# Performance work log

Hardware: AMD Instinct MI355X
Metric: run time of the kernel (lower is better)

## Reference

```python
"""One inference step (prompt group + sample group) of a 2-layer hybrid decoder trunk.

Each layer: RMSNorm -> ONE combined input projection whose columns are split into two
parallel head groups that read the same normalised input:
  group A: sliding-window (WINDOW=128) grouped-query softmax attention with learned
           per-head attention sinks and partial rotary (first quarter of head dims,
           theta=500000), computed over banded query blocks;
  group B: HGRN2 gated linear recurrence with state expansion (per-layer learned lower
           bound on the forget gate, outer-product state, output gate), chunkwise form;
concatenated over groups -> ONE output projection -> residual add; then RMSNorm ->
squared-ReLU MLP -> residual add. One final RMSNorm.

Inputs:
  x_prompt   (BATCH, SEQ, D_MODEL)           positions 0..SEQ-1
  x_sample   (DEC_BATCH, DEC_SEQ, D_MODEL)   positions PAST_LEN..PAST_LEN+DEC_SEQ-1
  cache_k    (DEPTH, DEC_BATCH, WINDOW, ATT_KV_HEADS, HEAD_DIM)  rotated keys of positions PAST_LEN-WINDOW..PAST_LEN-1
  cache_v    (DEPTH, DEC_BATCH, WINDOW, ATT_KV_HEADS, HEAD_DIM)
  state_hgrn (DEPTH, DEC_BATCH, HG_HEADS, HG_DK, HG_DV)          HGRN2 state after PAST_LEN tokens
  weights (stacked over DEPTH).
Output tuple:
  (y_prompt (BATCH, SEQ, D_MODEL),
   y_sample (DEC_BATCH, DEC_SEQ, D_MODEL),
   new_cache_k_prompt (DEPTH, BATCH, WINDOW, ATT_KV_HEADS, HEAD_DIM),
   new_cache_v_prompt (DEPTH, BATCH, WINDOW, ATT_KV_HEADS, HEAD_DIM),
   new_state_prompt   (DEPTH, BATCH, HG_HEADS, HG_DK, HG_DV),
   new_cache_k_sample (DEPTH, DEC_BATCH, WINDOW, ATT_KV_HEADS, HEAD_DIM),
   new_cache_v_sample (DEPTH, DEC_BATCH, WINDOW, ATT_KV_HEADS, HEAD_DIM),
   new_state_sample   (DEPTH, DEC_BATCH, HG_HEADS, HG_DK, HG_DV))
"""
import jax, jax.numpy as jnp
from jax import lax

D_MODEL = 1024
BATCH = 4
SEQ = 4096
DEPTH = 2
DEC_BATCH = 128
DEC_SEQ = 4
PAST_LEN = 16384

ATT_HEADS = 8
ATT_KV_HEADS = 2
HEAD_DIM = 64
GROUP = ATT_HEADS // ATT_KV_HEADS
ATT_WIDTH = ATT_HEADS * HEAD_DIM
KV_WIDTH = ATT_KV_HEADS * HEAD_DIM
WINDOW = 128
Q_BLOCK = 128
ROT_DIM = HEAD_DIM // 4
ROPE_THETA = 500000.0
HG_HEADS = 4
HG_DK = 128
HG_DV = 128
HG_KEY_WIDTH = HG_HEADS * HG_DK
HG_VAL_WIDTH = HG_HEADS * HG_DV
HG_CHUNK = 32
MIX_WIDTH = ATT_WIDTH + HG_VAL_WIDTH
IN_WIDTH = ATT_WIDTH + 2 * KV_WIDTH + 2 * HG_KEY_WIDTH + 2 * HG_VAL_WIDTH
D_FF = 4 * D_MODEL
EPS = 1e-6


def rms_norm(x, g):
    xf = x.astype(jnp.float32)
    y = xf * lax.rsqrt(jnp.mean(xf * xf, axis=-1, keepdims=True) + EPS)
    return (y * g.astype(jnp.float32)).astype(x.dtype)


def partial_rotary(x, pos):
    half = ROT_DIM // 2
    inv_freq = jnp.power(ROPE_THETA, -jnp.arange(half, dtype=jnp.float32) * (2.0 / ROT_DIM))
    ang = pos.astype(jnp.float32)[:, None] * inv_freq[None, :]
    cos = jnp.cos(ang)[None, :, None, :]
    sin = jnp.sin(ang)[None, :, None, :]
    xf = x.astype(jnp.float32)
    x1 = xf[..., :half]
    x2 = xf[..., half:ROT_DIM]
    out = jnp.concatenate([x1 * cos - x2 * sin, x2 * cos + x1 * sin, xf[..., ROT_DIM:]], axis=-1)
    return out.astype(x.dtype)


def window_attention(q, k_full, v_full, n_prefix_valid, sinks):
    B, L = q.shape[0], q.shape[1]
    qb = min(Q_BLOCK, L)
    n_blk = L // qb
    span = qb + WINDOW
    key_idx = jnp.arange(n_blk)[:, None] * qb + jnp.arange(span)[None, :]
    kb = k_full[:, key_idx]
    vb = v_full[:, key_idx]
    qg = q.reshape(B, n_blk, qb, ATT_KV_HEADS, GROUP, HEAD_DIM)
    scores = jnp.einsum('bnqkgd,bnskd->bnkgqs', qg, kb,
                        preferred_element_type=jnp.float32) * (HEAD_DIM ** -0.5)
    q_idx = WINDOW + jnp.arange(n_blk)[:, None] * qb + jnp.arange(qb)[None, :]
    dist = q_idx[:, :, None] - key_idx[:, None, :]
    allowed = (dist >= 0) & (dist <= WINDOW) & (key_idx[:, None, :] >= WINDOW - n_prefix_valid)
    scores = jnp.where(allowed[None, :, None, None, :, :], scores, -jnp.inf)
    sink = sinks.astype(jnp.float32).reshape(ATT_KV_HEADS, GROUP)[None, None, :, :, None, None]
    m = jnp.maximum(jnp.max(scores, axis=-1, keepdims=True), sink)
    p = jnp.exp(scores - m)
    denom = jnp.sum(p, axis=-1, keepdims=True) + jnp.exp(sink - m)
    out = jnp.einsum('bnkgqs,bnskd->bnqkgd', (p / denom).astype(v_full.dtype), vb)
    return out.reshape(B, L, ATT_WIDTH)


def hgrn2_recurrence(q, k, v, log_f, s0):
    B, L = q.shape[0], q.shape[1]
    c = min(HG_CHUNK, L)
    n = -(-L // c)
    pad = n * c - L

    def prep(a):
        a = jnp.pad(a.astype(jnp.float32), ((0, 0), (0, pad), (0, 0), (0, 0)))
        return a.reshape(B, n, c, HG_HEADS, a.shape[-1]).transpose(1, 0, 3, 2, 4)

    qc, kc, vc, gc = prep(q), prep(k), prep(v), prep(log_f)
    causal = jnp.tril(jnp.ones((c, c), dtype=bool))

    def step(S, inp):
        qi, ki, vi, gi = inp
        b = jnp.cumsum(gi, axis=2)
        o_inter = jnp.einsum('bhtd,bhde->bhte', qi * jnp.exp(b), S)
        diff = b[:, :, :, None, :] - b[:, :, None, :, :]
        decay = jnp.exp(jnp.where(causal[None, None, :, :, None], diff, -jnp.inf))
        a = jnp.einsum('bhtd,bhsd,bhtsd->bhts', qi, ki, decay)
        o = o_inter + jnp.einsum('bhts,bhse->bhte', a, vi)
        b_last = b[:, :, -1:, :]
        S_new = jnp.exp(b_last[:, :, 0, :, None]) * S + \
            jnp.einsum('bhsd,bhse->bhde', ki * jnp.exp(b_last - b), vi)
        return S_new, o

    S_fin, o = lax.scan(step, s0.astype(jnp.float32), (qc, kc, vc, gc))
    o = o.transpose(1, 0, 3, 2, 4).reshape(B, n * c, HG_HEADS, HG_DV)[:, :L]
    return o, S_fin


def mixer(h, k_prefix, v_prefix, s0, pos0, n_prefix_valid, w_in_l, sinks_l, lb_l, out_norm_l):
    B, L, _ = h.shape
    proj = jnp.einsum('bld,de->ble', h, w_in_l)
    widths = [ATT_WIDTH, KV_WIDTH, KV_WIDTH, HG_KEY_WIDTH, HG_KEY_WIDTH, HG_VAL_WIDTH]
    splits = []
    acc = 0
    for wd in widths:
        acc += wd
        splits.append(acc)
    q_a, k_a, v_a, q_h, f_h, i_h, g_h = jnp.split(proj, splits, axis=-1)

    pos = pos0 + jnp.arange(L, dtype=jnp.int32)
    q_a = partial_rotary(q_a.reshape(B, L, ATT_HEADS, HEAD_DIM), pos)
    k_a = partial_rotary(k_a.reshape(B, L, ATT_KV_HEADS, HEAD_DIM), pos)
    v_a = v_a.reshape(B, L, ATT_KV_HEADS, HEAD_DIM)
    k_full = jnp.concatenate([k_prefix.astype(k_a.dtype), k_a], axis=1)
    v_full = jnp.concatenate([v_prefix.astype(v_a.dtype), v_a], axis=1)
    att_out = window_attention(q_a, k_full, v_full, n_prefix_valid, sinks_l)
    new_k = k_full[:, -WINDOW:]
    new_v = v_full[:, -WINDOW:]

    z = f_h.astype(jnp.float32).reshape(B, L, HG_HEADS, HG_DK)
    lb = lb_l.reshape(HG_HEADS, HG_DK)
    log_f = jnp.logaddexp(jnp.log(lb), jnp.log1p(-lb) + jax.nn.log_sigmoid(z))
    k_in = (1.0 - lb) * jax.nn.sigmoid(-z)
    q_in = jax.nn.silu(q_h.astype(jnp.float32)).reshape(B, L, HG_HEADS, HG_DK)
    v_in = i_h.reshape(B, L, HG_HEADS, HG_DV)
    o, S_fin = hgrn2_recurrence(q_in, k_in, v_in, log_f, s0)
    gate = jax.nn.silu(g_h.astype(jnp.float32)).reshape(B, L, HG_HEADS, HG_DV)
    hg_out = (rms_norm(o, out_norm_l) * gate).reshape(B, L, HG_VAL_WIDTH)

    mix = jnp.concatenate([att_out.astype(h.dtype), hg_out.astype(h.dtype)], axis=-1)
    return mix, new_k, new_v, S_fin.astype(s0.dtype)


def trunk(x, k_bufs, v_bufs, states, pos0, n_prefix_valid, attn_norm, w_in, att_sinks,
          lower_bounds, hgrn_out_norm, w_o, mlp_norm, w_up, w_down, final_norm):
    new_ks, new_vs, new_ss = [], [], []
    for l in range(DEPTH):
        h = rms_norm(x, attn_norm[l])
        mix, nk, nv, ns = mixer(h, k_bufs[l], v_bufs[l], states[l], pos0, n_prefix_valid,
                                w_in[l], att_sinks[l], lower_bounds[l], hgrn_out_norm[l])
        x = x + jnp.einsum('ble,ed->bld', mix, w_o[l])
        h = rms_norm(x, mlp_norm[l])
        u = jnp.square(jax.nn.relu(jnp.einsum('bld,df->blf', h, w_up[l])))
        x = x + jnp.einsum('blf,fd->bld', u, w_down[l])
        new_ks.append(nk)
        new_vs.append(nv)
        new_ss.append(ns)
    return rms_norm(x, final_norm), jnp.stack(new_ks), jnp.stack(new_vs), jnp.stack(new_ss)


def setup_inputs(seed: int = 0) -> dict:
    key = jax.random.key(seed)
    ks = jax.random.split(key, 16)
    f32 = jnp.float32
    nrm = lambda k, shape: jax.random.normal(k, shape, dtype=f32)
    return {
        'x_prompt': nrm(ks[0], (BATCH, SEQ, D_MODEL)),
        'x_sample': nrm(ks[1], (DEC_BATCH, DEC_SEQ, D_MODEL)),
        'cache_k': nrm(ks[2], (DEPTH, DEC_BATCH, WINDOW, ATT_KV_HEADS, HEAD_DIM)),
        'cache_v': nrm(ks[3], (DEPTH, DEC_BATCH, WINDOW, ATT_KV_HEADS, HEAD_DIM)),
        'state_hgrn': 0.3 * nrm(ks[4], (DEPTH, DEC_BATCH, HG_HEADS, HG_DK, HG_DV)),
        'attn_norm': 1.0 + 0.02 * nrm(ks[5], (DEPTH, D_MODEL)),
        'w_in': nrm(ks[6], (DEPTH, D_MODEL, IN_WIDTH)) * D_MODEL ** -0.5,
        'att_sinks': 0.5 * nrm(ks[7], (DEPTH, ATT_HEADS)),
        'hgrn_lower_bounds': 0.1 * nrm(ks[8], (DEPTH, HG_KEY_WIDTH)),
        'hgrn_out_norm': 1.0 + 0.02 * nrm(ks[9], (DEPTH, HG_DV)),
        'w_o': nrm(ks[10], (DEPTH, MIX_WIDTH, D_MODEL)) * MIX_WIDTH ** -0.5,
        'mlp_norm': 1.0 + 0.02 * nrm(ks[11], (DEPTH, D_MODEL)),
        'w_up': nrm(ks[12], (DEPTH, D_MODEL, D_FF)) * D_MODEL ** -0.5,
        'w_down': nrm(ks[13], (DEPTH, D_FF, D_MODEL)) * D_FF ** -0.5,
        'final_norm': 1.0 + 0.02 * nrm(ks[14], (D_MODEL,)),
    }


def reference(x_prompt, x_sample, cache_k, cache_v, state_hgrn, attn_norm, w_in, att_sinks,
              hgrn_lower_bounds, hgrn_out_norm, w_o, mlp_norm, w_up, w_down, final_norm):
    p = jax.nn.softmax(hgrn_lower_bounds.astype(jnp.float32), axis=0)
    lower_bounds = jnp.maximum(jnp.cumsum(p, axis=0) - p[0:1], 0.0)
    weights = (attn_norm, w_in, att_sinks, lower_bounds, hgrn_out_norm, w_o, mlp_norm, w_up, w_down, final_norm)

    zero_kv = jnp.zeros((DEPTH, BATCH, WINDOW, ATT_KV_HEADS, HEAD_DIM), dtype=x_prompt.dtype)
    zero_s = jnp.zeros((DEPTH, BATCH, HG_HEADS, HG_DK, HG_DV), dtype=state_hgrn.dtype)
    y_prompt, nk_p, nv_p, ns_p = trunk(x_prompt, zero_kv, zero_kv, zero_s, 0, 0, *weights)

    y_sample, nk_s, nv_s, ns_s = trunk(x_sample, cache_k, cache_v, state_hgrn, PAST_LEN,
                                       min(WINDOW, PAST_LEN), *weights)
    return (y_prompt, y_sample, nk_p, nv_p, ns_p, nk_s, nv_s, ns_s)
```

## Files before the change

### kernel.hip

```cpp
#include <hip/hip_runtime.h>
#include <cstdio>
#include <cstdint>
#include <cmath>

namespace pg8 {
#define PG8_LAS __attribute__((address_space(3)))
typedef unsigned short bf16_t;
typedef short bf16x8 __attribute__((ext_vector_type(8)));
typedef float f32x4 __attribute__((ext_vector_type(4)));
typedef unsigned u32x4 __attribute__((ext_vector_type(4)));
typedef unsigned u32x2 __attribute__((ext_vector_type(2)));
constexpr int BM = 256, BK = 64, HALF = 128, HTB = HALF * BK * 2, STAGE_BYTES = 8 * HTB, NXCD = 8, WGM = 4;

__host__ __device__ __forceinline__ int lds_byte(int r, int c) { const int st = (r >> 4) * 2 + (c >> 5), rr = r & 15, cc = c & 31, ob = rr * 64 + cc * 2; return st * 1024 + (ob ^ (((ob >> 9) & 1) << 5)); }
__host__ __device__ __forceinline__ void stage_rc(int b, int& R, int& C) { const int st = b / 1024, sb = b % 1024, swz = sb ^ (((sb >> 9) & 1) << 5); R = (st >> 1) * 16 + swz / 64; C = (st & 1) * 32 + (swz % 64) / 2; }
__host__ __device__ __forceinline__ int perm32(int rho) { const int n = rho >> 4, i = rho & 15; return 8 * (i >> 2) + 4 * n + (i & 3); }

struct Unit { int pm, pn; };
struct Gemm { const bf16_t* A; const bf16_t* Bt; int M, N, K; };

struct StaticOrder {
    int nM, nN, nwg, G, c, nMm, nwgm;
    __host__ __device__ void init(int M, int N, int G_, int c_) { nM = M / BM; nN = N / BM; nwg = nM * nN; G = G_; c = c_; nMm = nM & ~7; nwgm = nMm * nN; }
    __host__ __device__ bool next(int i, Unit& u) const {
        const long L = (long)i * G + c; if (L >= nwg) return false;
        if (L >= nwgm) { const int s = (int)L - nwgm; u.pm = nMm + s / nN; u.pn = s % nN; return true; }
        int wgid = (int)L; { const int q = nwgm / NXCD, r = nwgm % NXCD, xcd = wgid % NXCD, off = wgid / NXCD; wgid = (xcd < r ? xcd * (q + 1) : r * (q + 1) + (xcd - r) * q) + off; }
        const int nig = WGM * nN, gid = wgid / nig, fm = gid * WGM, gsz = (nMm - fm) < WGM ? (nMm - fm) : WGM;
        u.pm = fm + ((wgid % nig) % gsz); u.pn = (wgid % nig) / gsz; return true;
    }
    __device__ __forceinline__ void a_ready(const Unit&) const {}
    __device__ __forceinline__ void done(const Unit&) const {}
};

__device__ __forceinline__ unsigned cvt_pk_bf16(float lo, float hi) { unsigned r; asm volatile("v_cvt_pk_bf16_f32 %0, %1, %2" : "=v"(r) : "v"(lo), "v"(hi)); return r; }

constexpr int NTOK_P = 16384, PW = 2816;
constexpr float RMS_EPS = 1e-6f;
constexpr float QSCALE = 0.125f * 1.4426950408889634f;

__device__ __forceinline__ void row_rstd8(const float* ssq, int row0, int fq, float (&rs)[8]) {
    f32x4 p[8];
#pragma unroll
    for (int i = 0; i < 8; ++i) p[i] = *(const f32x4*)(ssq + (size_t)(row0 + (i >> 2) * HALF + (i & 3) * 16) * 16 + 4 * fq);
#pragma unroll
    for (int i = 0; i < 8; ++i) { float s = (p[i][0] + p[i][1]) + (p[i][2] + p[i][3]); s += __shfl_xor(s, 16); s += __shfl_xor(s, 32); rs[i] = __builtin_amdgcn_rsqf(s * (1.0f / 1024.0f) + RMS_EPS); }
}

struct EpiIn {
    static constexpr bool PERM = true, AFTER_DRAIN = false;
    __device__ __forceinline__ bool perm() const { return true; }
    bf16_t* P; const float* ssq; const float* rot; const float* lb;
    float* nk_p; float* nv_p; float* nk_s; float* nv_s;
    __device__ __forceinline__ void row_part(const f32x4& a00, const f32x4& a01, const f32x4& a10, const f32x4& a11, int row, int pn, int type, bool rotw, int colw, int fq, const float r) const {
        f32x4 cs[4];
        if (rotw) { const int pidx = row < NTOK_P ? (row & 4095) : 4096 + ((row - NTOK_P) & 3);
#pragma unroll
            for (int i = 0; i < 4; ++i) cs[i] = *(const f32x4*)(rot + (size_t)pidx * 16 + 4 * i); }
#pragma unroll
        for (int bj = 0; bj < 2; ++bj) {
            float v[8];
#pragma unroll
            for (int e = 0; e < 4; ++e) { v[e] = (bj == 0 ? a00[e] : a10[e]) * r; v[4 + e] = (bj == 0 ? a01[e] : a11[e]) * r; }
            const int col = pn * BM + bj * HALF + colw;
            if (type == 0 || (type == 1 && bj == 0)) {
                if (rotw) {
#pragma unroll
                    for (int e = 0; e < 8; ++e) { const float pr = __shfl_xor(v[e], 16); const float c = cs[e >> 1][(e & 1) * 2], s = cs[e >> 1][(e & 1) * 2 + 1];
                        const float rr = (fq == 0) ? (v[e] * c - pr * s) : (v[e] * c + pr * s); v[e] = (fq < 2) ? rr : v[e]; }
                }
                if (type == 0) {
#pragma unroll
                    for (int e = 0; e < 8; ++e) v[e] *= QSCALE;
                }
            } else if (type == 2) {
#pragma unroll
                for (int e = 0; e < 8; ++e) v[e] = v[e] * __builtin_amdgcn_rcpf(1.0f + __builtin_amdgcn_exp2f(-1.4426950408889634f * v[e]));
            } else if (type == 3) {
                const f32x4 l0 = *(const f32x4*)(lb + (col - 1280)), l1 = *(const f32x4*)(lb + (col - 1280) + 4);
#pragma unroll
                for (int e = 0; e < 8; ++e) { const float lbv = e < 4 ? l0[e & 3] : l1[e & 3]; const float z = fmaxf(v[e], -80.f);
                    const float sg = __builtin_amdgcn_rcpf(1.0f + __builtin_amdgcn_exp2f(-1.4426950408889634f * z));
                    v[e] = __builtin_amdgcn_logf(lbv + (1.0f - lbv) * sg); }
            }
            u32x4 w; w.x = cvt_pk_bf16(v[0], v[1]); w.y = cvt_pk_bf16(v[2], v[3]); w.z = cvt_pk_bf16(v[4], v[5]); w.w = cvt_pk_bf16(v[6], v[7]);
            *(u32x4*)(P + (size_t)row * PW + col) = w;
            if (type == 1) {
                bool inc; float* dst;
                if (row < NTOK_P) { const int t = row & 4095, b = row >> 12; inc = t >= 3968; dst = (bj == 0 ? nk_p : nv_p) + ((size_t)(b * 128 + (t - 3968)) * 128 + colw); }
                else { const int r2 = row - NTOK_P, sb = r2 >> 2, i = r2 & 3; inc = true; dst = (bj == 0 ? nk_s : nv_s) + ((size_t)(sb * 128 + 124 + i) * 128 + colw); }
                if (inc) { *(f32x4*)dst = (f32x4){v[0], v[1], v[2], v[3]}; *(f32x4*)(dst + 4) = (f32x4){v[4], v[5], v[6], v[7]}; }
            }
        }
        asm volatile("" ::: "memory");
    }
    __device__ __forceinline__ void operator()(const f32x4 (&acc)[2][2][4][2], const Unit& u, int wr, int wc, int fr, int fq) const {
        const int pn = u.pn, row0 = u.pm * BM + wr * 64 + fr, colw = wc * 32 + 8 * fq;
        int type;
        if (pn < 2) type = 0; else if (pn == 2) type = 1; else if (pn < 5) type = 2; else if (pn < 7) type = 3; else if (pn < 9) type = 4; else type = 2;
        const bool rotw = ((wc & 1) == 0) && (type <= 1);
        float rs[8]; row_rstd8(ssq, row0, fq, rs);
#define EPIIN_ROW(ai, m) row_part(acc[ai][0][m][0], acc[ai][0][m][1], acc[ai][1][m][0], acc[ai][1][m][1], row0 + (ai) * HALF + (m) * 16, pn, type, rotw, colw, fq, rs[(ai) * 4 + (m)])
        EPIIN_ROW(0, 0); EPIIN_ROW(0, 1); EPIIN_ROW(0, 2); EPIIN_ROW(0, 3); EPIIN_ROW(1, 0); EPIIN_ROW(1, 1); EPIIN_ROW(1, 2); EPIIN_ROW(1, 3);
#undef EPIIN_ROW
    }
};
struct EpiUp {
    static constexpr bool PERM = true, AFTER_DRAIN = false;
    __device__ __forceinline__ bool perm() const { return true; }
    bf16_t* O; int ldc; const float* ssq;
    __device__ __forceinline__ void operator()(const f32x4 (&acc)[2][2][4][2], const Unit& u, int wr, int wc, int fr, int fq) const {
        const int row0 = u.pm * BM + wr * 64 + fr, col0 = u.pn * BM + wc * 32 + 8 * fq;
        float rs[8]; row_rstd8(ssq, row0, fq, rs);
#pragma unroll
        for (int ai = 0; ai < 2; ++ai)
#pragma unroll
            for (int m = 0; m < 4; ++m) { bf16_t* rowp = O + (size_t)(row0 + ai * HALF + m * 16) * ldc + col0; const float r = rs[ai * 4 + m];
#pragma unroll
                for (int bj = 0; bj < 2; ++bj) { f32x4 v0 = acc[ai][bj][m][0] * r, v1 = acc[ai][bj][m][1] * r;
#pragma unroll
                    for (int e = 0; e < 4; ++e) { const float a = fmaxf(v0[e], 0.f), b = fmaxf(v1[e], 0.f); v0[e] = a * a; v1[e] = b * b; }
                    u32x4 w; w.x = cvt_pk_bf16(v0[0], v0[1]); w.y = cvt_pk_bf16(v0[2], v0[3]); w.z = cvt_pk_bf16(v1[0], v1[1]); w.w = cvt_pk_bf16(v1[2], v1[3]);
                    *(u32x4*)(rowp + bj * HALF) = w; } }
    }
};
struct EpiRes {
    static constexpr bool PERM = true, AFTER_DRAIN = false;
    __device__ __forceinline__ bool perm() const { return true; }
    bf16_t* xb; float* ssq;
    __device__ __forceinline__ void init(f32x4 (&acc)[2][2][4][2], const Unit& u, int wr, int wc, int fr, int fq) const {
        const int row0 = u.pm * BM + wr * 64 + fr, col0 = u.pn * BM + wc * 32 + 8 * fq;
#pragma unroll
        for (int ai = 0; ai < 2; ++ai)
#pragma unroll
            for (int m = 0; m < 4; ++m)
#pragma unroll
                for (int bj = 0; bj < 2; ++bj) { const u32x4 w = *(const u32x4*)(xb + (size_t)(row0 + ai * HALF + m * 16) * 1024 + col0 + bj * HALF);
                    acc[ai][bj][m][0] = (f32x4){__builtin_bit_cast(float, w.x << 16), __builtin_bit_cast(float, w.x & 0xffff0000u), __builtin_bit_cast(float, w.y << 16), __builtin_bit_cast(float, w.y & 0xffff0000u)};
                    acc[ai][bj][m][1] = (f32x4){__builtin_bit_cast(float, w.z << 16), __builtin_bit_cast(float, w.z & 0xffff0000u), __builtin_bit_cast(float, w.w << 16), __builtin_bit_cast(float, w.w & 0xffff0000u)}; }
    }
    __device__ __forceinline__ void operator()(const f32x4 (&acc)[2][2][4][2], const Unit& u, int wr, int wc, int fr, int fq) const {
        const int row0 = u.pm * BM + wr * 64 + fr, col0 = u.pn * BM + wc * 32 + 8 * fq;
#pragma unroll
        for (int ai = 0; ai < 2; ++ai)
#pragma unroll
            for (int m = 0; m < 4; ++m) {
                const int row = row0 + ai * HALF + m * 16; float ss = 0.f;
#pragma unroll
                for (int bj = 0; bj < 2; ++bj) {
                    const f32x4 x0 = acc[ai][bj][m][0], x1 = acc[ai][bj][m][1];
                    ss += ((x0[0] * x0[0] + x0[1] * x0[1]) + (x0[2] * x0[2] + x0[3] * x0[3])) + ((x1[0] * x1[0] + x1[1] * x1[1]) + (x1[2] * x1[2] + x1[3] * x1[3]));
                    u32x4 w; w.x = cvt_pk_bf16(x0[0], x0[1]); w.y = cvt_pk_bf16(x0[2], x0[3]); w.z = cvt_pk_bf16(x1[0], x1[1]); w.w = cvt_pk_bf16(x1[2], x1[3]);
                    *(u32x4*)(xb + (size_t)row * 1024 + col0 + bj * HALF) = w;
                }
                ss += __shfl_xor(ss, 16); ss += __shfl_xor(ss, 32);
                if (fq == 0) ssq[(size_t)row * 16 + u.pn * 4 + wc] = ss;
            }
    }
};
struct EpiAny {
    static constexpr bool AFTER_DRAIN = false;
    int kind, l;
    unsigned char* ws; float* out; const float* x_p; const float* x_s;
    size_t o_rot, o_lb, o_ssq, ssq_stride, o_proj, o_xb, o_u;
    size_t f_nkp, f_nvp, f_nks, f_nvs;
    __device__ __forceinline__ bool perm() const { return true; }
    __device__ __forceinline__ void init(f32x4 (&acc)[2][2][4][2], const Unit& u, int wr, int wc, int fr, int fq) const {
        if (kind >= 2) { EpiRes E{(bf16_t*)(ws + o_xb), nullptr}; E.init(acc, u, wr, wc, fr, fq); }
        else {
#pragma unroll
            for (int a = 0; a < 2; ++a)
#pragma unroll
                for (int b = 0; b < 2; ++b)
#pragma unroll
                    for (int m = 0; m < 4; ++m)
#pragma unroll
                        for (int n = 0; n < 2; ++n) acc[a][b][m][n] = (f32x4){0.f, 0.f, 0.f, 0.f};
        }
    }
    __device__ __forceinline__ void operator()(const f32x4 (&acc)[2][2][4][2], const Unit& u, int wr, int wc, int fr, int fq) const {
        if (kind == 0) { EpiIn E{(bf16_t*)(ws + o_proj), (const float*)(ws + o_ssq + (size_t)(2 * l) * ssq_stride), (const float*)(ws + o_rot), (const float*)(ws + o_lb) + l * 512,
                                 out + f_nkp + (size_t)l * 65536, out + f_nvp + (size_t)l * 65536, out + f_nks + (size_t)l * 2097152, out + f_nvs + (size_t)l * 2097152}; E(acc, u, wr, wc, fr, fq); }
        else if (kind == 1) { EpiUp E{(bf16_t*)(ws + o_u), 4096, (const float*)(ws + o_ssq + (size_t)(2 * l + 1) * ssq_stride)}; E(acc, u, wr, wc, fr, fq); }
        else { EpiRes E{(bf16_t*)(ws + o_xb), (float*)(ws + o_ssq + (size_t)(2 * l + (kind == 2 ? 1 : 2)) * ssq_stride)}; E(acc, u, wr, wc, fr, fq); }
    }
};

template <class Epi, class Sched, bool ALIGN_EPI = false, bool SP2 = false>
__device__ __forceinline__ void gemm_phase(PG8_LAS unsigned char* lds, const Gemm g, const Sched& S, const Epi& E, const int tid) {
    const int wid = __builtin_amdgcn_readfirstlane(tid >> 6), lane = tid & 63, wr = wid >> 2, wc = wid & 3, fr = lane & 15, fq = lane >> 4;
    const int K = g.K, nt = K / BK;
    unsigned voffA[2], voffB[2];
#pragma unroll
    for (int i = 0; i < 2; ++i) { int R, C; stage_rc(tid * 16 + i * 8192, R, C); const int Rb = E.perm() ? ((R & ~31) + perm32(R & 31)) : R;
        voffA[i] = (unsigned)(R * K + C) * 2u; voffB[i] = (unsigned)(Rb * K + C) * 2u; }
    const size_t kstep = (size_t)(BK * 2);
    const size_t hstep = (size_t)HALF * K * 2;
    const size_t tstep = 2 * hstep;
    const unsigned ldsw = (unsigned)wid * 1024u;
    const int aoff = lds_byte(wr * 64 + fr, fq * 8), boff = lds_byte(wc * 32 + fr, fq * 8);
#define PG8_SA(b, h) (((b) * 2 + (h)) * HTB)
#define PG8_SB(b, h) ((4 + (b) * 2 + (h)) * HTB)
#define PG8_STAGE(bufoff, gbase, voff) do { _Pragma("unroll") for (int _i = 0; _i < 2; ++_i) \
        __builtin_amdgcn_global_load_lds((const unsigned*)((const char*)(gbase) + (voff)[_i]), (PG8_LAS unsigned*)(lds + (bufoff) + ldsw + _i * 8192), 16, 0, 0); } while (0)
#define PG8_LDA(dst, b, h) do { _Pragma("unroll") for (int m = 0; m < 4; ++m) _Pragma("unroll") for (int k = 0; k < 2; ++k) dst[m][k] = *(const PG8_LAS bf16x8*)(lds + PG8_SA(b, h) + aoff + m * 2048 + k * 1024); } while (0)
#define PG8_LDB(dst, b, h) do { _Pragma("unroll") for (int n = 0; n < 2; ++n) _Pragma("unroll") for (int k = 0; k < 2; ++k) dst[n][k] = *(const PG8_LAS bf16x8*)(lds + PG8_SB(b, h) + boff + n * 2048 + k * 1024); } while (0)
#define PG8_MMA(ai, bj, At, Bt) do { __builtin_amdgcn_s_setprio(1); _Pragma("unroll") for (int m = 0; m < 4; ++m) _Pragma("unroll") for (int n = 0; n < 2; ++n) _Pragma("unroll") for (int k = 0; k < 2; ++k) \
        acc[ai][bj][m][n] = __builtin_amdgcn_mfma_f32_16x16x32_bf16(Bt[n][k], At[m][k], acc[ai][bj][m][n], 0, 0, 0); __builtin_amdgcn_s_setprio(0); } while (0)
#define PG8_WAIT_V(n) asm volatile("s_waitcnt vmcnt(" #n ")" ::: "memory")
#define PG8_WAIT_L(n) asm volatile("s_waitcnt lgkmcnt(" #n ")" ::: "memory")
#define PG8_BAR __builtin_amdgcn_s_barrier()
#define PG8_SCHED __builtin_amdgcn_sched_barrier(0)
    Unit cur, nxt; int ui = 0;
    if (!S.next(0, cur)) return;
    f32x4 acc[2][2][4][2];
    bf16x8 At[4][2], B0[2][2], B1[2][2];
    const char* cA = (const char*)g.A + (size_t)cur.pm * tstep; const char* cB = (const char*)g.Bt + (size_t)cur.pn * tstep;
    S.a_ready(cur);
    E.init(acc, cur, wr, wc, fr, fq);
    if constexpr (SP2) {
        PG8_STAGE(PG8_SB(0, 0), cB, voffB); PG8_STAGE(PG8_SB(0, 1), cB + hstep, voffB); PG8_STAGE(PG8_SA(0, 0), cA, voffA); PG8_STAGE(PG8_SA(0, 1), cA + hstep, voffA);
        if (wr == 1) PG8_BAR;
        PG8_WAIT_V(2); PG8_BAR;
        PG8_STAGE(PG8_SB(1, 0), cB + kstep, voffB); PG8_STAGE(PG8_SA(1, 0), cA + kstep, voffA); PG8_STAGE(PG8_SB(1, 1), cB + hstep + kstep, voffB);
        PG8_WAIT_V(6); PG8_BAR;
    } else {
        PG8_STAGE(PG8_SB(0, 0), cB, voffB); PG8_STAGE(PG8_SA(0, 0), cA, voffA); PG8_STAGE(PG8_SB(0, 1), cB + hstep, voffB); PG8_STAGE(PG8_SA(0, 1), cA + hstep, voffA);
        if (wr == 1) PG8_BAR;
        PG8_WAIT_V(4); PG8_BAR;
        PG8_STAGE(PG8_SB(1, 0), cB + kstep, voffB); PG8_STAGE(PG8_SA(1, 0), cA + kstep, voffA); PG8_STAGE(PG8_SB(1, 1), cB + hstep + kstep, voffB);
        PG8_WAIT_V(6); PG8_BAR;
    }
#pragma unroll
    for (int a = 0; a < 2; ++a)
#pragma unroll
        for (int b = 0; b < 2; ++b)
#pragma unroll
            for (int m = 0; m < 4; ++m) asm volatile("" : "+v"(acc[a][b][m][0]), "+v"(acc[a][b][m][1]));
    for (;;) {
        const bool has_next = S.next(ui + 1, nxt);
        const char* nA = has_next ? (const char*)g.A + (size_t)nxt.pm * tstep : cA; const char* nB = has_next ? (const char*)g.Bt + (size_t)nxt.pn * tstep : cB;
        for (int t = 0; t < nt; t += 2) {
            const bool last = (t == nt - 2);
            const char* a1 = cA + (size_t)(t + 1) * kstep;
            const char* a2 = last ? nA : cA + (size_t)(t + 2) * kstep; const char* b2 = last ? nB : cB + (size_t)(t + 2) * kstep;
            const char* a3 = a2 + kstep; const char* b3 = b2 + kstep;
            if (last && has_next) S.a_ready(nxt);
            if constexpr (SP2) {
            PG8_LDB(B0, 0, 0); PG8_LDB(B1, 0, 1); PG8_SCHED; PG8_LDA(At, 0, 0); PG8_STAGE(PG8_SA(1, 1), a1 + hstep, voffA);
            PG8_WAIT_V(8); PG8_WAIT_L(0); PG8_BAR; PG8_MMA(0, 0, At, B0); PG8_MMA(0, 1, At, B1); PG8_BAR; PG8_SCHED;
            PG8_LDA(At, 0, 1); PG8_STAGE(PG8_SB(0, 0), b2, voffB); PG8_STAGE(PG8_SB(0, 1), b2 + hstep, voffB); PG8_STAGE(PG8_SA(0, 0), a2, voffA);
            PG8_WAIT_V(8); PG8_WAIT_L(0); PG8_BAR; PG8_MMA(1, 0, At, B0); PG8_MMA(1, 1, At, B1); PG8_BAR; PG8_SCHED;
            PG8_LDB(B0, 1, 0); PG8_LDB(B1, 1, 1); PG8_SCHED; PG8_LDA(At, 1, 0); PG8_STAGE(PG8_SA(0, 1), a2 + hstep, voffA);
            PG8_WAIT_V(8); PG8_WAIT_L(0); PG8_BAR; PG8_MMA(0, 0, At, B0); PG8_MMA(0, 1, At, B1); PG8_BAR; PG8_SCHED;
            PG8_LDA(At, 1, 1); PG8_STAGE(PG8_SB(1, 0), b3, voffB); PG8_STAGE(PG8_SB(1, 1), b3 + hstep, voffB); PG8_STAGE(PG8_SA(1, 0), a3, voffA);
            PG8_WAIT_V(8); PG8_WAIT_L(0); PG8_BAR; PG8_MMA(1, 0, At, B0); PG8_MMA(1, 1, At, B1); PG8_BAR; PG8_SCHED;
            } else {
            PG8_LDB(B0, 0, 0); PG8_SCHED; PG8_LDA(At, 0, 0); PG8_STAGE(PG8_SA(1, 1), a1 + hstep, voffA);
            PG8_WAIT_L(8); PG8_BAR; PG8_WAIT_L(0); PG8_MMA(0, 0, At, B0); PG8_BAR; PG8_SCHED;
            PG8_LDB(B1, 0, 1); PG8_STAGE(PG8_SB(0, 0), b2, voffB);
            PG8_BAR; PG8_WAIT_L(0); PG8_MMA(0, 1, At, B1); PG8_BAR;
            PG8_LDA(At, 0, 1); PG8_STAGE(PG8_SA(0, 0), a2, voffA);
            PG8_BAR; PG8_WAIT_L(0); PG8_MMA(1, 0, At, B0); PG8_BAR; PG8_SCHED;
            PG8_STAGE(PG8_SB(0, 1), b2 + hstep, voffB);
            PG8_WAIT_V(6); PG8_BAR; PG8_MMA(1, 1, At, B1); PG8_BAR;
            PG8_LDB(B0, 1, 0); PG8_SCHED; PG8_LDA(At, 1, 0); PG8_STAGE(PG8_SA(0, 1), a2 + hstep, voffA);
            PG8_WAIT_L(8); PG8_BAR; PG8_WAIT_L(0); PG8_MMA(0, 0, At, B0); PG8_BAR; PG8_SCHED;
            PG8_LDB(B1, 1, 1); PG8_STAGE(PG8_SB(1, 0), b3, voffB);
            PG8_BAR; PG8_WAIT_L(0); PG8_MMA(0, 1, At, B1); PG8_BAR;
            PG8_LDA(At, 1, 1); PG8_STAGE(PG8_SA(1, 0), a3, voffA);
            PG8_BAR; PG8_WAIT_L(0); PG8_MMA(1, 0, At, B0); PG8_BAR; PG8_SCHED;
            PG8_STAGE(PG8_SB(1, 1), b3 + hstep, voffB);
            PG8_WAIT_V(6); PG8_BAR; PG8_MMA(1, 1, At, B1); PG8_BAR;
            }
        }
        if constexpr (ALIGN_EPI) { if (wr == 0) PG8_BAR; }
        if constexpr (!Epi::AFTER_DRAIN) { E(acc, cur, wr, wc, fr, fq); S.done(cur); }
        if (!has_next) break;
        E.init(acc, nxt, wr, wc, fr, fq);
        cur = nxt; cA = nA; cB = nB; ++ui;
        if constexpr (ALIGN_EPI) { if (wr == 1) PG8_BAR; }
    }
    PG8_WAIT_V(0);
    if constexpr (!ALIGN_EPI) { if (wr == 0) PG8_BAR; }
    PG8_BAR;
#undef PG8_SA
#undef PG8_SB
#undef PG8_STAGE
#undef PG8_LDA
#undef PG8_LDB
#undef PG8_MMA
#undef PG8_WAIT_V
#undef PG8_WAIT_L
#undef PG8_BAR
#undef PG8_SCHED
}
}

constexpr int NWAVES = 8;
#ifndef REP_PRO
#define REP_PRO 1
#endif
#ifndef REP_ATT
#define REP_ATT 1
#endif
#ifndef REP_P1
#define REP_P1 1
#endif
#ifndef REP_P2
#define REP_P2 1
#endif
#ifndef REP_SMP
#define REP_SMP 1
#endif
#ifndef REP_GIN
#define REP_GIN 1
#endif
#ifndef REP_GUP
#define REP_GUP 1
#endif
#ifndef REP_SG
#define REP_SG 1
#endif
constexpr int D = 1024, SEQ = 4096, NB = 4, NTP = NB * SEQ, DB = 128, DS = 4, NTS = DB * DS, M = NTP + NTS;
constexpr int DEPTH = 2, PASTLEN = 16384, WIN = 128;
constexpr int INW = 2816, FF = 4096;
constexpr int C_QA = 0, C_KA = 512, C_VA = 640, C_QH = 768, C_FH = 1280, C_IH = 1792, C_GH = 2304;
constexpr float EPS = 1e-6f;
constexpr float LOG2E = 1.4426950408889634f;
constexpr int NPOS = 4100;
constexpr size_t OFF_Y = 0, OFF_NKP = (size_t)M * D, OFF_NVP = OFF_NKP + 131072, OFF_NSP = OFF_NVP + 131072, OFF_NKS = OFF_NSP + 524288,
                 OFF_NVS = OFF_NKS + 4194304, OFF_NSS = OFF_NVS + 4194304, OUT_TOTAL = OFF_NSS + 16777216;
constexpr size_t MiB = 1u << 20;
constexpr size_t WS_CTL = 0, CTL_ZERO_BYTES = 64 * 1024;
constexpr size_t WS_ROT = 1 * MiB;
constexpr size_t WS_LB = 1 * MiB + 512 * 1024;
constexpr size_t WS_SSQ = 2 * MiB, SSQ_STRIDE = 1310720;
constexpr size_t WS_WIN = 10 * MiB, WS_WO = 21 * MiB, WS_WUP = 25 * MiB, WS_WDN = 41 * MiB;
constexpr size_t WS_XB = 57 * MiB;
constexpr size_t WS_HG = 90 * MiB;
constexpr size_t WS_BIG = 107 * MiB;
constexpr size_t WS_PROJ = WS_BIG, WS_MIX = 198 * MiB, WS_U = WS_BIG, WS_MIXS = 239 * MiB, WS_END = 240 * MiB;
static_assert(WS_SSQ + 5 * SSQ_STRIDE <= WS_WIN && WS_PROJ + (size_t)M * INW * 2 <= WS_MIX && WS_MIX + (size_t)M * D * 2 <= WS_MIXS && WS_U + (size_t)M * FF * 2 <= WS_MIXS && WS_MIXS + (size_t)NTS * D * 2 <= WS_END, "ws map");
static_assert(WS_WIN + (size_t)DEPTH * INW * D * 2 <= WS_WO && WS_XB + (size_t)M * D * 2 <= WS_HG, "ws map 2");

constexpr int RING_OFF = 0, RING_BYTES = 131072, LDSCTL_OFF = RING_BYTES, MISC_OFF = LDSCTL_OFF + 320, LDS_BYTES = 147456;

#define GAS __attribute__((address_space(1)))
#define LAS __attribute__((address_space(3)))
typedef unsigned short bf16;
typedef unsigned v4u __attribute__((ext_vector_type(4)));
typedef float f32x4 __attribute__((ext_vector_type(4)));
typedef GAS unsigned gu32;
#define RLX_AGENT __ATOMIC_RELAXED, __HIP_MEMORY_SCOPE_AGENT
#define LDS_WAIT() asm volatile("s_waitcnt lgkmcnt(0)" ::: "memory")
#define WG_BAR() do { asm volatile("s_waitcnt lgkmcnt(0)" ::: "memory"); __builtin_amdgcn_s_barrier(); asm volatile("" ::: "memory"); } while (0)
__device__ __forceinline__ unsigned f2bf(float f) { unsigned u = __builtin_bit_cast(unsigned, f); return (u + 0x7fffu + ((u >> 16) & 1u)) >> 16; }
__device__ __forceinline__ unsigned pk2(float lo, float hi) { return f2bf(lo) | (f2bf(hi) << 16); }
__device__ __forceinline__ unsigned pkb(float lo, float hi) { return pg8::cvt_pk_bf16(lo, hi); }
__device__ __forceinline__ unsigned pkb1(float v) { return pg8::cvt_pk_bf16(v, v); }
__device__ __forceinline__ float bf2f(bf16 v) { return __builtin_bit_cast(float, (unsigned)v << 16); }
__device__ __forceinline__ float wave_sum(float v) {
#pragma unroll
    for (int o = 1; o < 64; o <<= 1) v += __shfl_xor(v, o);
    return v;
}
__device__ __forceinline__ float wave_max(float v) {
#pragma unroll
    for (int o = 1; o < 64; o <<= 1) v = fmaxf(v, __shfl_xor(v, o));
    return v;
}

#define XB_TMO      128
#define XB_XCNT(j)  (256  + 64 * (j))
#define XB_XSUB(j)  (1280 + 64 * (j))
#define XB_XGEN(j)  (2304 + 64 * (j))
#define XB_TOP      3328
#define XB_TOPGEN   3392
#define XCD_BAR_WORDS 3456
#define XB_SPIN_CAP (1u << 18)
__device__ __forceinline__ unsigned xb_ld(unsigned* p)              { return __hip_atomic_load(p, __ATOMIC_RELAXED, __HIP_MEMORY_SCOPE_AGENT); }
__device__ __forceinline__ unsigned xb_add(unsigned* p, unsigned v) { return __hip_atomic_fetch_add(p, v, __ATOMIC_RELAXED, __HIP_MEMORY_SCOPE_AGENT); }
__device__ __forceinline__ unsigned xb_xcc_id() { return (unsigned)__builtin_amdgcn_s_getreg((3 << 11) | 20) & 0xFu; }
#define XB_SPIN(cond, bar) do { unsigned _sp = 0; while (cond) { __builtin_amdgcn_s_sleep(1); \
    if ((++_sp & 255u) == 0u) { if (xb_ld(&(bar)[XB_TMO])) break; if (_sp > XB_SPIN_CAP) { atomicAdd(&(bar)[XB_TMO], 1u); break; } } } } while (0)
struct XcdBarrier { unsigned* bar; unsigned x; volatile LAS unsigned* st; };
__device__ __forceinline__ XcdBarrier xcd_barrier_post(unsigned* bar, volatile LAS unsigned* st) {
    XcdBarrier b; b.bar = bar; b.x = xb_xcc_id(); b.st = st;
    if (threadIdx.x == 0) (void)xb_add(&bar[XB_XCNT(b.x)], 1u);
    return b;
}
__device__ __forceinline__ void xcd_barrier_complete(unsigned* bar, unsigned x, unsigned& nloc, unsigned& nx) {
    const unsigned G = gridDim.x * gridDim.y * gridDim.z;
    unsigned sum, cnt, mine, sp = 0u;
    for (;;) {
        sum = 0u; cnt = 0u; mine = 0u;
#pragma unroll
        for (unsigned j = 0; j < 16; ++j) { const unsigned c = xb_ld(&bar[XB_XCNT(j)]); sum += c; cnt += (c > 0u) ? 1u : 0u; mine = (j == x) ? c : mine; }
        if (sum == G) break;
        __builtin_amdgcn_s_sleep(1);
        if ((++sp & 255u) == 0u) { if (xb_ld(&bar[XB_TMO])) break; if (sp > XB_SPIN_CAP) { atomicAdd(&bar[XB_TMO], 1u); break; } }
    }
    nloc = mine > 0u ? mine : 1u; nx = cnt > 0u ? cnt : 1u;
}
__device__ __forceinline__ void xcd_arrive(const XcdBarrier& b) {
    asm volatile("s_waitcnt vmcnt(0)" ::: "memory");
    __syncthreads();
    if (threadIdx.x == 0) {
        unsigned* bar = b.bar;
        __builtin_amdgcn_s_waitcnt(0);
        unsigned nloc = b.st[0], nx = b.st[1];
        if (nloc == 0u) { xcd_barrier_complete(bar, b.x, nloc, nx); b.st[0] = nloc; b.st[1] = nx; }
        const unsigned old = xb_add(&bar[XB_XSUB(b.x)], 1u);
        const unsigned gen = old / nloc;
        if (old + 1u == (gen + 1u) * nloc) {
            __builtin_amdgcn_fence(__ATOMIC_RELEASE, "agent");
            asm volatile("s_waitcnt vmcnt(0)" ::: "memory");
            const unsigned og = xb_add(&bar[XB_TOP], 1u);
            const unsigned tg = og / nx;
            if (og + 1u == (tg + 1u) * nx) xb_add(&bar[XB_TOPGEN], 1u);
            (void)tg;
        }
        b.st[3] = gen;
    }
}
__device__ __forceinline__ void xcd_wait(const XcdBarrier& b) {
    if (threadIdx.x == 0) {
        unsigned* bar = b.bar;
        const unsigned tok = b.st[3];
        XB_SPIN(xb_ld(&bar[XB_TOPGEN]) == tok, bar);
        __builtin_amdgcn_fence(__ATOMIC_ACQUIRE, "agent");
        asm volatile("s_waitcnt vmcnt(0)" ::: "memory");
    }
    __syncthreads();
}
__device__ __forceinline__ void xcd_barrier(const XcdBarrier& b) { xcd_arrive(b); xcd_wait(b); }
constexpr int CW_BAR = 4096;

struct Args {
    const float* in[15]; float* out; unsigned char* ws;
    double invf[8];
    int ph_lo, ph_hi;
};

__device__ __forceinline__ void p0_transpose_item(const float* W, int K, int N, bf16* WT, const float* g, LAS float* scr, int item, int lane) {
    const int nblk = N / 32, kb = item / nblk, nb = item % nblk, k0 = 64 * kb, n0 = 32 * nb;
    float wv[32];
#pragma unroll
    for (int i = 0; i < 32; ++i) wv[i] = W[(size_t)(k0 + 2 * i + (lane >> 5)) * N + n0 + (lane & 31)];
#pragma unroll
    for (int i = 0; i < 32; ++i) { const int kk = 2 * i + (lane >> 5); const float gs = g ? g[k0 + kk] : 1.0f; scr[kk * 33 + (lane & 31)] = wv[i] * gs; }
    LDS_WAIT(); asm volatile("" ::: "memory");
    const int c = lane & 7;
#pragma unroll
    for (int j = 0; j < 4; ++j) { const int n = (lane >> 3) + 8 * j; const LAS float* s = scr + (8 * c) * 33 + n;
        v4u o; o.x = pg8::cvt_pk_bf16(s[0 * 33], s[1 * 33]); o.y = pg8::cvt_pk_bf16(s[2 * 33], s[3 * 33]); o.z = pg8::cvt_pk_bf16(s[4 * 33], s[5 * 33]); o.w = pg8::cvt_pk_bf16(s[6 * 33], s[7 * 33]);
        *(GAS v4u*)(WT + (size_t)(n0 + n) * K + k0 + 8 * c) = o; }
    LDS_WAIT(); asm volatile("" ::: "memory");
}

constexpr int I_IN = (D / 64) * (INW / 32), I_O = (D / 64) * (D / 32), I_UP = (D / 64) * (FF / 32), I_DN = (FF / 64) * (D / 32), PER_L = I_IN + I_O + I_UP + I_DN;
__device__ __forceinline__ void convert_weights(const Args& a, LAS unsigned char* lds, int gw, int NGW, int lo, int hi, int i0, int i1, int wave, int lane) {
    unsigned char* ws = a.ws;
    LAS float* scr = (LAS float*)(lds + RING_OFF + wave * 16384);
    for (int i = i0; i < i1; ++i) {
        const int it = lo + gw + i * NGW; if (it >= hi) break;
        const int l = it / PER_L; int r = it % PER_L;
        if (r < I_IN) { p0_transpose_item(a.in[6] + (size_t)l * D * INW, D, INW, (bf16*)(ws + WS_WIN) + (size_t)l * INW * D, a.in[5] + l * D, scr, r, lane); continue; } r -= I_IN;
        if (r < I_O)  { p0_transpose_item(a.in[10] + (size_t)l * D * D, D, D, (bf16*)(ws + WS_WO) + (size_t)l * D * D, nullptr, scr, r, lane); continue; } r -= I_O;
        if (r < I_UP) { p0_transpose_item(a.in[12] + (size_t)l * D * FF, D, FF, (bf16*)(ws + WS_WUP) + (size_t)l * FF * D, a.in[11] + l * D, scr, r, lane); continue; } r -= I_UP;
        p0_transpose_item(a.in[13] + (size_t)l * FF * D, FF, D, (bf16*)(ws + WS_WDN) + (size_t)l * D * FF, nullptr, scr, r, lane);
    }
}
__device__ __forceinline__ void copy_caches(const Args& a, int gt, int NGT, int i0, int i1) {
    constexpr int PER = 3968, TOTAL = DEPTH * DB * 2 * PER;
    for (int it = i0; it < i1; ++it) {
        const int b0 = gt + it * 8 * NGT; if (b0 >= TOTAL) break;
        f32x4 t[8];
#pragma unroll
        for (int u = 0; u < 8; ++u) { const int i = b0 + u * NGT; if (i < TOTAL) { const int slab = i / PER, w = i % PER, kv = slab & 1, ls = slab >> 1;
            t[u] = *((const GAS f32x4*)((kv ? a.in[3] : a.in[2]) + ((size_t)ls * 128 + 4) * 128) + w); } }
#pragma unroll
        for (int u = 0; u < 8; ++u) { const int i = b0 + u * NGT; if (i < TOTAL) { const int slab = i / PER, w = i % PER, kv = slab & 1, ls = slab >> 1;
            *((GAS f32x4*)(a.out + (kv ? OFF_NVS : OFF_NKS) + (size_t)ls * 128 * 128) + w) = t[u]; } }
    }
}
constexpr int CACHE_ITERS = 2;

__device__ __forceinline__ void phase_prologue(const Args& a, LAS unsigned char* lds, int vcu, int G, int wave, int lane, int tid) {
    unsigned char* ws = a.ws;
    const int gw = vcu * NWAVES + wave, NGW = G * NWAVES;
    convert_weights(a, lds, gw, NGW, 0, I_IN, 0, (I_IN + NGW - 1) / NGW, wave, lane);
    for (int m0 = gw; m0 < M; m0 += 2 * NGW) {
        f32x4 v[2][4];
#pragma unroll
        for (int u = 0; u < 2; ++u) { const int m = m0 + u * NGW; if (m < M) {
            const float* xrow = (m < NTP) ? a.in[0] + (size_t)m * D : a.in[1] + (size_t)(m - NTP) * D;
            const GAS f32x4* xr = (const GAS f32x4*)xrow + lane;
#pragma unroll
            for (int j = 0; j < 4; ++j) v[u][j] = xr[64 * j]; } }
#pragma unroll
        for (int u = 0; u < 2; ++u) { const int m = m0 + u * NGW; if (m < M) {
            float s = 0.f;
#pragma unroll
            for (int j = 0; j < 4; ++j) s += (v[u][j].x * v[u][j].x + v[u][j].y * v[u][j].y) + (v[u][j].z * v[u][j].z + v[u][j].w * v[u][j].w);
            s = wave_sum(s);
            GAS unsigned long long* o8 = (GAS unsigned long long*)((bf16*)(ws + WS_XB) + (size_t)m * D) + lane;
#pragma unroll
            for (int j = 0; j < 4; ++j) o8[64 * j] = (unsigned long long)pg8::cvt_pk_bf16(v[u][j].x, v[u][j].y) | ((unsigned long long)pg8::cvt_pk_bf16(v[u][j].z, v[u][j].w) << 32);
            if (lane < 16) ((float*)(ws + WS_SSQ))[(size_t)m * 16 + lane] = (lane == 0) ? s : 0.f; } }
    }
    const int gt = vcu * (NWAVES * 64) + tid, NGT = G * NWAVES * 64;
    for (int i = gt; i < NPOS * 8; i += NGT) {
        const int p = i >> 3, j = i & 7; const int pos = p < 4096 ? p : PASTLEN + (p - 4096);
        const double rev = (double)pos * a.invf[j] * 0.15915494309189535; const float fr = (float)(rev - rint(rev));
        float* rt = (float*)(ws + WS_ROT) + (size_t)i * 2; rt[0] = __builtin_amdgcn_cosf(fr); rt[1] = __builtin_amdgcn_sinf(fr);
    }
    for (int i = gt; i < 512; i += NGT) {
        const float a0 = a.in[8][i], a1 = a.in[8][512 + i], mx = fmaxf(a0, a1), e0 = expf(a0 - mx), e1 = expf(a1 - mx), p0 = e0 / (e0 + e1), p1 = e1 / (e0 + e1);
        float* lbp = (float*)(ws + WS_LB); lbp[i] = fmaxf(p0 - p0, 0.f); lbp[512 + i] = fmaxf((p0 + p1) - p0, 0.f);
    }
}

__device__ __forceinline__ void phase_final_norm(const Args& a, int vcu, int G, int wave, int lane) {
    const int gw = vcu * NWAVES + wave, NGW = G * NWAVES;
    const GAS f32x4* gp = (const GAS f32x4*)a.in[14] + lane;
    f32x4 g[4];
#pragma unroll
    for (int j = 0; j < 4; ++j) g[j] = gp[64 * j];
    for (int m = gw; m < M; m += NGW) {
        const GAS pg8::u32x2* xr = (const GAS pg8::u32x2*)((const bf16*)(a.ws + WS_XB) + (size_t)m * D) + lane;
        GAS f32x4* yr = (GAS f32x4*)(a.out + (size_t)m * D) + lane;
        f32x4 v[4]; float s = 0.f;
#pragma unroll
        for (int j = 0; j < 4; ++j) { const pg8::u32x2 w = xr[64 * j];
            v[j] = (f32x4){__builtin_bit_cast(float, w.x << 16), __builtin_bit_cast(float, w.x & 0xffff0000u), __builtin_bit_cast(float, w.y << 16), __builtin_bit_cast(float, w.y & 0xffff0000u)};
            s += (v[j].x * v[j].x + v[j].y * v[j].y) + (v[j].z * v[j].z + v[j].w * v[j].w); }
        const float rstd = __builtin_amdgcn_rsqf(wave_sum(s) * (1.0f / D) + EPS);
#pragma unroll
        for (int j = 0; j < 4; ++j) yr[64 * j] = v[j] * rstd * g[j];
    }
}

namespace att {
typedef short bf16x8 __attribute__((ext_vector_type(8)));
typedef short s16x4 __attribute__((ext_vector_type(4)));
typedef float f32x16 __attribute__((ext_vector_type(16)));
constexpr int QP = 528, KP = 144, VP = 192, Q_OFF = 0, K_OFF = 64 * QP, V_OFF = K_OFF + 192 * KP, O_OFF = V_OFF + 192 * VP, LDS_NEED = O_OFF + 8 * 4096;
static_assert(LDS_NEED <= RING_BYTES, "attention LDS map");
__device__ __forceinline__ s16x4 tr16(LAS const unsigned char* p) { return __builtin_bit_cast(s16x4, __builtin_amdgcn_ds_read_tr16_b64_v4i16((LAS s16x4*)p)); }
__device__ __forceinline__ v4u pack8(const f32x4 a, const f32x4 b) { v4u r; r.x = pkb(a[0], a[1]); r.y = pkb(a[2], a[3]); r.z = pkb(b[0], b[1]); r.w = pkb(b[2], b[3]); return r; }
#define U_PROMPT(un) ((un) < 512)
#define U_KVH(un) ((un) & 1)
#define U_Q0(un) ((((un) >> 1) & 63) * 64)
#define U_B(un) ((un) >> 7)
#define U_SB(un) (((un) - 512) >> 1)
__device__ __forceinline__ void load_unit(const int un, const bf16* PROJ, const int tid, v4u (&pf)[6], v4u (&pq)[4]) {
    const int kvh = U_KVH(un);
    if (U_PROMPT(un)) {
        const int q0 = U_Q0(un), b = U_B(un);
#pragma unroll
        for (int i = 0; i < 3; ++i) {
            const int idx = tid + 512 * i, kk = idx >> 3, c = idx & 7, tk = q0 - 128 + kk;
            pf[2 * i] = (v4u){0u, 0u, 0u, 0u}; pf[2 * i + 1] = pf[2 * i];
            if (tk >= 0) { const bf16* rp = PROJ + (size_t)(b * SEQ + tk) * INW; pf[2 * i] = *(const v4u*)(rp + C_KA + kvh * 64 + c * 8); pf[2 * i + 1] = *(const v4u*)(rp + C_VA + kvh * 64 + c * 8); }
        }
#pragma unroll
        for (int i = 0; i < 4; ++i) { const int idx = tid + 512 * i, r = idx >> 5, c16 = idx & 31; pq[i] = *(const v4u*)(PROJ + (size_t)(b * SEQ + q0 + r) * INW + C_QA + kvh * 256 + c16 * 8); }
    } else {
        pq[0] = (v4u){0u, 0u, 0u, 0u};
        if (tid < 128) pq[0] = *(const v4u*)(PROJ + (size_t)(NTP + U_SB(un) * 4 + (tid >> 5)) * INW + C_QA + kvh * 256 + (tid & 31) * 8);
    }
}
__device__ __forceinline__ void store_unit(const int un, LAS unsigned char* lds, const int tid, const v4u (&pf)[6], const v4u (&pq)[4]) {
    if (U_PROMPT(un)) {
#pragma unroll
        for (int i = 0; i < 3; ++i) { const int idx = tid + 512 * i, kk = idx >> 3, c = idx & 7; *(LAS v4u*)(lds + K_OFF + kk * KP + c * 16) = pf[2 * i]; *(LAS v4u*)(lds + V_OFF + kk * VP + c * 16) = pf[2 * i + 1]; }
#pragma unroll
        for (int i = 0; i < 4; ++i) { const int idx = tid + 512 * i, r = idx >> 5, c16 = idx & 31; *(LAS v4u*)(lds + Q_OFF + r * QP + c16 * 16) = pq[i]; }
    } else if (tid < 128) *(LAS v4u*)(lds + Q_OFF + (tid >> 5) * QP + (tid & 31) * 16) = pq[0];
}
__device__ __forceinline__ void stage_sample(const int un, LAS unsigned char* lds, const bf16* PROJ, const float* ck, const float* cv, const int tid) {
    const int sb = U_SB(un), kvh = U_KVH(un);
#pragma unroll
    for (int i = 0; i < 3; ++i) {
        const int idx = tid + 512 * i, kk = idx >> 3, c = idx & 7;
        v4u kx = (v4u){0u, 0u, 0u, 0u}, vx = kx;
        if (kk < 128) { const size_t o = ((size_t)(sb * 128 + kk) * 2 + kvh) * 64 + c * 8;
            kx = pack8(*(const f32x4*)(ck + o), *(const f32x4*)(ck + o + 4)); vx = pack8(*(const f32x4*)(cv + o), *(const f32x4*)(cv + o + 4)); }
        else if (kk < 132) { const bf16* rp = PROJ + (size_t)(NTP + sb * 4 + (kk - 128)) * INW; kx = *(const v4u*)(rp + C_KA + kvh * 64 + c * 8); vx = *(const v4u*)(rp + C_VA + kvh * 64 + c * 8); }
        *(LAS v4u*)(lds + K_OFF + kk * KP + c * 16) = kx; *(LAS v4u*)(lds + V_OFF + kk * VP + c * 16) = vx;
    }
}
template <int LEVEL>
__device__ __forceinline__ void compute(LAS unsigned char* lds, const bool active, const int hq, const int hl, const int qlrow, const size_t orow0, const int nvalid,
                                        const int kk0, const int klo, const int khi, const float* sinks, bf16* MIXB, const int lane, const int wave) {
    const int ql = lane & 31, h = lane >> 5;
    if (active && LEVEL >= 2) {
        bf16x8 qf[4];
#pragma unroll
        for (int ks = 0; ks < 4; ++ks) qf[ks] = *(const LAS bf16x8*)(lds + Q_OFF + qlrow * QP + (hl * 64 + 16 * ks + 8 * h) * 2);
        f32x16 s[5];
#pragma unroll
        for (int kt = 0; kt < 5; ++kt) {
            s[kt] = (f32x16){0.f, 0.f, 0.f, 0.f, 0.f, 0.f, 0.f, 0.f, 0.f, 0.f, 0.f, 0.f, 0.f, 0.f, 0.f, 0.f};
#pragma unroll
            for (int ks = 0; ks < 4; ++ks) { const bf16x8 a = *(const LAS bf16x8*)(lds + K_OFF + (kk0 + 32 * kt + ql) * KP + (16 * ks + 8 * h) * 2); s[kt] = __builtin_amdgcn_mfma_f32_32x32x16_bf16(a, qf[ks], s[kt], 0, 0, 0); }
        }
        if constexpr (LEVEL == 2) { asm volatile("" :: "v"(s[0]), "v"(s[1]), "v"(s[2]), "v"(s[3]), "v"(s[4])); return; }
        float mx = -INFINITY;
#pragma unroll
        for (int kt = 0; kt < 5; ++kt)
#pragma unroll
            for (int r = 0; r < 16; ++r) { const int kk = kk0 + 32 * kt + (r & 3) + 8 * (r >> 2) + 4 * h; const bool ok = (kk >= klo) && (kk <= khi); const float v = ok ? s[kt][r] : -INFINITY; s[kt][r] = v; mx = fmaxf(mx, v); }
        mx = fmaxf(mx, __shfl_xor(mx, 32));
        const float sk = sinks[hq] * LOG2E; mx = fmaxf(mx, sk);
        float sum = 0.f;
#pragma unroll
        for (int kt = 0; kt < 5; ++kt)
#pragma unroll
            for (int r = 0; r < 16; ++r) { const float p = __builtin_amdgcn_exp2f(s[kt][r] - mx); s[kt][r] = p; sum += p; }
        sum += __shfl_xor(sum, 32); sum += __builtin_amdgcn_exp2f(sk - mx);
        const float inv = __builtin_amdgcn_rcpf(sum);
        if constexpr (LEVEL == 3) { asm volatile("" :: "v"(s[0]), "v"(s[1]), "v"(s[2]), "v"(s[3]), "v"(s[4]), "v"(inv)); return; }
        f32x16 o[2];
        o[0] = (f32x16){0.f, 0.f, 0.f, 0.f, 0.f, 0.f, 0.f, 0.f, 0.f, 0.f, 0.f, 0.f, 0.f, 0.f, 0.f, 0.f}; o[1] = o[0];
        const int vrow = 4 * h + ((lane & 15) >> 2), vcol = 16 * ((lane >> 4) & 1) + 4 * (lane & 3);
#pragma unroll
        for (int kt = 0; kt < 5; ++kt)
#pragma unroll
            for (int st = 0; st < 2; ++st) {
                v4u pw; pw.x = pkb(s[kt][8 * st + 0], s[kt][8 * st + 1]); pw.y = pkb(s[kt][8 * st + 2], s[kt][8 * st + 3]); pw.z = pkb(s[kt][8 * st + 4], s[kt][8 * st + 5]); pw.w = pkb(s[kt][8 * st + 6], s[kt][8 * st + 7]);
                const bf16x8 pb = __builtin_bit_cast(bf16x8, pw);
#pragma unroll
                for (int mt = 0; mt < 2; ++mt) {
                    const LAS unsigned char* vp = lds + V_OFF + (kk0 + 32 * kt + 16 * st + vrow) * VP + (32 * mt + vcol) * 2;
                    const s16x4 lo = tr16(vp), hi = tr16(vp + 8 * VP);
                    const bf16x8 a = (bf16x8){lo[0], lo[1], lo[2], lo[3], hi[0], hi[1], hi[2], hi[3]};
                    o[mt] = __builtin_amdgcn_mfma_f32_32x32x16_bf16(a, pb, o[mt], 0, 0, 0);
                }
            }
        if constexpr (LEVEL == 4) { asm volatile("" :: "v"(o[0]), "v"(o[1]), "v"(inv)); return; }
        LAS unsigned char* ost = lds + O_OFF + wave * 4096;
#pragma unroll
        for (int mt = 0; mt < 2; ++mt)
#pragma unroll
            for (int rg = 0; rg < 4; ++rg) { pg8::u32x2 wv; wv.x = pkb(o[mt][4 * rg] * inv, o[mt][4 * rg + 1] * inv); wv.y = pkb(o[mt][4 * rg + 2] * inv, o[mt][4 * rg + 3] * inv);
                *(LAS pg8::u32x2*)(ost + ql * 128 + (((4 * mt + rg) ^ (ql & 7)) * 16) + h * 8) = wv; }
        LDS_WAIT();
#pragma unroll
        for (int i = 0; i < 4; ++i) { const int row = (lane >> 3) + 8 * i, ch = lane & 7;
            const v4u v = *(const LAS v4u*)(ost + row * 128 + ((ch ^ (row & 7)) * 16));
            if (row < nvalid) *(v4u*)(MIXB + (orow0 + row) * D + hq * 64 + ch * 8) = v; }
    }
}
template <int LEVEL>
__device__ __forceinline__ void run(LAS unsigned char* lds, const bf16* PROJ, const float* ck, const float* cv, const float* sinks, bf16* MIXB, bf16* MIXS, const int first, const int stride, const int nun, const int tid) {
    if (first >= nun) return;
    const int lane = tid & 63, wave = __builtin_amdgcn_readfirstlane(tid >> 6), ql = lane & 31;
    v4u pf[6], pq[4];
    int un = first;
    load_unit(un, PROJ, tid, pf, pq);
    for (;;) {
        store_unit(un, lds, tid, pf, pq);
        if (!U_PROMPT(un)) stage_sample(un, lds, PROJ, ck, cv, tid);
        WG_BAR();
        const int nxt = un + stride; const bool more = nxt < nun;
        if (more) load_unit(nxt, PROJ, tid, pf, pq);
        const int kvh = U_KVH(un);
        if (U_PROMPT(un)) { const int half = wave & 1, q0 = U_Q0(un); int klo = 32 * half + ql; if (128 - q0 > klo) klo = 128 - q0;
            compute<LEVEL>(lds, true, kvh * 4 + (wave >> 1), wave >> 1, 32 * half + ql, (size_t)U_B(un) * SEQ + q0 + 32 * half, 32, 32 * half, klo, 128 + 32 * half + ql, sinks, MIXB, lane, wave); }
        else { const bool v = ql < 4;
            compute<LEVEL>(lds, wave < 4, kvh * 4 + (wave & 3), wave & 3, ql & 3, (size_t)NTP + U_SB(un) * 4, 4, 0, v ? ql : 1, v ? 128 + ql : 0, sinks, MIXS, lane, wave); }
        WG_BAR();
        if (!more) break;
        un = nxt;
    }
}
}

namespace hg {
typedef short bf16x8 __attribute__((ext_vector_type(8)));
typedef short s16x4 __attribute__((ext_vector_type(4)));
typedef unsigned u32x2 __attribute__((ext_vector_type(2)));
constexpr int PQ = 272, PT = 320;
constexpr int T_Q = 0, T_KR = 8704, T_LF = 17408, T_KD = 27648, T_V = 37888, T_G = 48128, O_DEC = 56832, O_SSQ = 57344, LDS_NEED = 58368;
__device__ __forceinline__ s16x4 tr16(LAS const unsigned char* p) { return __builtin_bit_cast(s16x4, __builtin_amdgcn_ds_read_tr16_b64_v4i16((LAS s16x4*)p)); }
__device__ __forceinline__ float row16_sum(float v) {
    v += __builtin_bit_cast(float, __builtin_amdgcn_update_dpp(0, __builtin_bit_cast(int, v), 0x128, 0xf, 0xf, false));
    v += __builtin_bit_cast(float, __builtin_amdgcn_update_dpp(0, __builtin_bit_cast(int, v), 0x124, 0xf, 0xf, false));
    v += __builtin_bit_cast(float, __builtin_amdgcn_update_dpp(0, __builtin_bit_cast(int, v), 0x122, 0xf, 0xf, false));
    v += __builtin_bit_cast(float, __builtin_amdgcn_update_dpp(0, __builtin_bit_cast(int, v), 0x121, 0xf, 0xf, false));
    return v;
}
__device__ __forceinline__ bf16x8 cat(const s16x4 a, const s16x4 b) { return (bf16x8){a[0], a[1], a[2], a[3], b[0], b[1], b[2], b[3]}; }
__device__ __forceinline__ float ldsbf(LAS const unsigned char* p) { return bf2f(*(const LAS bf16*)p); }
__device__ __forceinline__ void stsbf(LAS unsigned char* p, float v) { *(LAS bf16*)p = (bf16)pkb(v, v); }
__device__ __forceinline__ bf16x8 pack8f(const f32x4 a, const f32x4 b) { v4u r; r.x = pkb(a[0], a[1]); r.y = pkb(a[2], a[3]); r.z = pkb(b[0], b[1]); r.w = pkb(b[2], b[3]); return __builtin_bit_cast(bf16x8, r); }

__device__ __forceinline__ void chunk_cumsum(LAS const unsigned char* lds, int d0, int lane, f32x4 (&bacc)[2]) {
    const int c = lane & 15, g = lane >> 4;
    const LAS unsigned char* p = lds + T_LF + (8 * g + (c >> 2)) * PT + (d0 + 4 * (c & 3)) * 2;
    const bf16x8 lfb = cat(tr16(p), tr16(p + 4 * PT));
#pragma unroll
    for (int mt = 0; mt < 2; ++mt) {
        const int t = 16 * mt + c; bf16x8 L;
#pragma unroll
        for (int j = 0; j < 8; ++j) L[j] = (8 * g + j <= t) ? (short)0x3F80 : (short)0;
        bacc[mt] = __builtin_amdgcn_mfma_f32_16x16x32_bf16(L, lfb, (f32x4){0.f, 0.f, 0.f, 0.f}, 0, 0, 0);
    }
}

__device__ __forceinline__ void pass1_item(LAS unsigned char* lds, const bf16* PROJ, float* USEG, float* DSEG, const int it, const int tid) {
    const int lane = tid & 63, wave = __builtin_amdgcn_readfirstlane(tid >> 6), c = lane & 15, g = lane >> 4, d0 = 16 * wave;
    const int chain = it >> 4, seg = it & 15, b = chain >> 2, h = chain & 3;
    const size_t row0 = (size_t)b * SEQ + seg * 256;
    const int srow = tid >> 4, sc16 = tid & 15;
    const bf16* gl = PROJ + (row0 + srow) * INW + h * 128 + sc16 * 8;
    v4u rl = *(const v4u*)(gl + C_FH), rv = *(const v4u*)(gl + C_IH);
    f32x4 S[8];
#pragma unroll
    for (int m = 0; m < 8; ++m) S[m] = (f32x4){0.f, 0.f, 0.f, 0.f};
    float logD = 0.f;
    for (int ch = 0; ch < 8; ++ch) {
        *(LAS v4u*)(lds + T_LF + srow * PT + sc16 * 16) = rl; *(LAS v4u*)(lds + T_V + srow * PT + sc16 * 16) = rv;
        if (ch < 7) { const bf16* gn = gl + (size_t)(ch + 1) * 32 * INW; rl = *(const v4u*)(gn + C_FH); rv = *(const v4u*)(gn + C_IH); }
        WG_BAR();
        f32x4 bacc[2]; chunk_cumsum(lds, d0, lane, bacc);
        const float blast = __shfl(bacc[1][3], 48 + c);
        logD += blast;
#pragma unroll
        for (int mt = 0; mt < 2; ++mt)
#pragma unroll
            for (int r = 0; r < 4; ++r) { const int t = 16 * mt + 4 * g + r; const float lf = ldsbf(lds + T_LF + t * PT + (d0 + c) * 2);
                stsbf(lds + T_KD + t * PT + (d0 + c) * 2, (1.0f - __builtin_amdgcn_exp2f(lf)) * __builtin_amdgcn_exp2f(blast - bacc[mt][r])); }
        if (g == 0) *(LAS float*)(lds + O_DEC + (d0 + c) * 4) = __builtin_amdgcn_exp2f(blast);
        WG_BAR();
        const LAS unsigned char* vp = lds + T_V + (4 * g + (c >> 2)) * PT + (d0 + 4 * (c & 3)) * 2;
        const bf16x8 vf = cat(tr16(vp), tr16(vp + 16 * PT));
#pragma unroll
        for (int m = 0; m < 8; ++m) {
            const f32x4 dc = *(const LAS f32x4*)(lds + O_DEC + (16 * m + 4 * g) * 4);
            const LAS unsigned char* kp = lds + T_KD + (4 * g + (c >> 2)) * PT + (16 * m + 4 * (c & 3)) * 2;
            const bf16x8 kf = cat(tr16(kp), tr16(kp + 16 * PT));
            S[m] = __builtin_amdgcn_mfma_f32_16x16x32_bf16(kf, vf, S[m] * dc, 0, 0, 0);
        }
        WG_BAR();
    }
    float* U = USEG + (size_t)it * 16384;
#pragma unroll
    for (int m = 0; m < 8; ++m)
#pragma unroll
        for (int r = 0; r < 4; ++r) U[(size_t)(16 * m + 4 * g + r) * 128 + d0 + c] = S[m][r];
    if (g == 0) DSEG[(size_t)it * 128 + d0 + c] = __builtin_amdgcn_exp2f(logD);
}

__device__ __forceinline__ void combine_phase(float* USEG, const float* DSEG, float* ns_p, int gt, int NGT) {
    for (int e = gt; e < 16 * 16384; e += NGT) {
        const int chain = e >> 14, idx = e & 16383, dk = idx >> 7;
        float u[16], dcy[16];
#pragma unroll
        for (int sg = 0; sg < 16; ++sg) { u[sg] = USEG[((size_t)(chain * 16 + sg) << 14) + idx]; dcy[sg] = DSEG[(size_t)(chain * 16 + sg) * 128 + dk]; }
        float S = 0.f;
#pragma unroll
        for (int sg = 0; sg < 16; ++sg) { USEG[((size_t)(chain * 16 + sg) << 14) + idx] = S; S = dcy[sg] * S + u[sg]; }
        ns_p[(size_t)chain * 16384 + idx] = S;
    }
}

constexpr int SET_BYTES = LDS_NEED;
static_assert(2 * SET_BYTES <= RING_BYTES, "two HGRN tile sets must fit the LDS ring");
__device__ __forceinline__ void p2_prepare(LAS unsigned char* lds, const int d0, const int lane) {
    const int c = lane & 15, g = lane >> 4;
    f32x4 bacc[2]; chunk_cumsum(lds, d0, lane, bacc);
    const float blast = __shfl(bacc[1][3], 48 + c);
#pragma unroll
    for (int mt = 0; mt < 2; ++mt)
#pragma unroll
        for (int r = 0; r < 4; ++r) { const int t = 16 * mt + 4 * g + r; const float bv = bacc[mt][r];
            const float lf = ldsbf(lds + T_LF + t * PT + (d0 + c) * 2), q = ldsbf(lds + T_Q + t * PQ + (d0 + c) * 2), k = 1.0f - __builtin_amdgcn_exp2f(lf);
            stsbf(lds + T_Q + t * PQ + (d0 + c) * 2, q * __builtin_amdgcn_exp2f(bv));
            stsbf(lds + T_KR + t * PQ + (d0 + c) * 2, k * __builtin_amdgcn_exp2f(fminf(-bv, 115.f)));
            stsbf(lds + T_KD + t * PT + (d0 + c) * 2, k * __builtin_amdgcn_exp2f(blast - bv)); }
    if (g == 0) *(LAS float*)(lds + O_DEC + (d0 + c) * 4) = __builtin_amdgcn_exp2f(blast);
}
__device__ __forceinline__ void pass2_item(LAS unsigned char* lds0, const bf16* PROJ, const float* USEG, const float* onorm, bf16* MIXB, const int it, const int tid) {
    const int lane = tid & 63, wave = __builtin_amdgcn_readfirstlane(tid >> 6), c = lane & 15, g = lane >> 4, d0 = 16 * wave;
    const int chain = it >> 4, seg = it & 15, b = chain >> 2, h = chain & 3;
    const size_t row0 = (size_t)b * SEQ + seg * 256;
    const int srow = tid >> 4, sc16 = tid & 15;
    const bf16* gl = PROJ + (row0 + srow) * INW + h * 128 + sc16 * 8;
    v4u rq = *(const v4u*)(gl + C_QH), rl = *(const v4u*)(gl + C_FH), rv = *(const v4u*)(gl + C_IH), rg = *(const v4u*)(gl + C_GH);
    f32x4 S[8];
    { const float* U = USEG + (size_t)it * 16384;
#pragma unroll
      for (int m = 0; m < 8; ++m)
#pragma unroll
          for (int r = 0; r < 4; ++r) S[m][r] = U[(size_t)(16 * m + 4 * g + r) * 128 + d0 + c]; }
    const float gn = onorm[d0 + c];
#define P2_WRITE_RAW(base) do { *(LAS v4u*)((base) + T_Q + srow * PQ + sc16 * 16) = rq; *(LAS v4u*)((base) + T_LF + srow * PT + sc16 * 16) = rl; \
        *(LAS v4u*)((base) + T_V + srow * PT + sc16 * 16) = rv; *(LAS v4u*)((base) + T_G + srow * PQ + sc16 * 16) = rg; } while (0)
#define P2_LOAD_RAW(ch) do { const bf16* gnx = gl + (size_t)(ch) * 32 * INW; rq = *(const v4u*)(gnx + C_QH); rl = *(const v4u*)(gnx + C_FH); rv = *(const v4u*)(gnx + C_IH); rg = *(const v4u*)(gnx + C_GH); } while (0)
    P2_WRITE_RAW(lds0); P2_LOAD_RAW(1);
    WG_BAR();
    p2_prepare(lds0, d0, lane);
    WG_BAR();
    for (int ch = 0; ch < 8; ++ch) {
        LAS unsigned char* lds = lds0 + (ch & 1) * SET_BYTES;
        LAS unsigned char* ldn = lds0 + ((ch & 1) ^ 1) * SET_BYTES;
        if (ch < 7) { P2_WRITE_RAW(ldn); if (ch < 6) P2_LOAD_RAW(ch + 2); }
        f32x4 o[2]; o[0] = (f32x4){0.f, 0.f, 0.f, 0.f}; o[1] = o[0];
#pragma unroll
        for (int ks = 0; ks < 4; ++ks) {
            const bf16x8 sb = pack8f(S[2 * ks], S[2 * ks + 1]);
#pragma unroll
            for (int mt = 0; mt < 2; ++mt) {
                const LAS unsigned char* qp = lds + T_Q + (16 * mt + c) * PQ + (32 * ks + 4 * g) * 2;
                const s16x4 a0 = *(const LAS s16x4*)qp, a1 = *(const LAS s16x4*)(qp + 32);
                o[mt] = __builtin_amdgcn_mfma_f32_16x16x32_bf16(cat(a0, a1), sb, o[mt], 0, 0, 0);
            }
        }
        f32x4 at[2][2];
#pragma unroll
        for (int ms = 0; ms < 2; ++ms)
#pragma unroll
            for (int nt = 0; nt < 2; ++nt) at[ms][nt] = (f32x4){0.f, 0.f, 0.f, 0.f};
#pragma unroll
        for (int ks = 0; ks < 4; ++ks) {
            bf16x8 ka[2], qb[2];
#pragma unroll
            for (int i = 0; i < 2; ++i) { ka[i] = *(const LAS bf16x8*)(lds + T_KR + (16 * i + c) * PQ + (32 * ks + 8 * g) * 2); qb[i] = *(const LAS bf16x8*)(lds + T_Q + (16 * i + c) * PQ + (32 * ks + 8 * g) * 2); }
#pragma unroll
            for (int ms = 0; ms < 2; ++ms)
#pragma unroll
                for (int nt = 0; nt < 2; ++nt) at[ms][nt] = __builtin_amdgcn_mfma_f32_16x16x32_bf16(ka[ms], qb[nt], at[ms][nt], 0, 0, 0);
        }
#pragma unroll
        for (int ms = 0; ms < 2; ++ms)
#pragma unroll
            for (int nt = 0; nt < 2; ++nt)
#pragma unroll
                for (int r = 0; r < 4; ++r) if (16 * ms + 4 * g + r > 16 * nt + c) at[ms][nt][r] = 0.f;
        const LAS unsigned char* vp = lds + T_V + (4 * g + (c >> 2)) * PT + (d0 + 4 * (c & 3)) * 2;
        const bf16x8 vf = cat(tr16(vp), tr16(vp + 16 * PT));
#pragma unroll
        for (int mt = 0; mt < 2; ++mt) o[mt] = __builtin_amdgcn_mfma_f32_16x16x32_bf16(pack8f(at[0][mt], at[1][mt]), vf, o[mt], 0, 0, 0);
#pragma unroll
        for (int m = 0; m < 8; ++m) {
            const f32x4 dc = *(const LAS f32x4*)(lds + O_DEC + (16 * m + 4 * g) * 4);
            const LAS unsigned char* kp = lds + T_KD + (4 * g + (c >> 2)) * PT + (16 * m + 4 * (c & 3)) * 2;
            S[m] = __builtin_amdgcn_mfma_f32_16x16x32_bf16(cat(tr16(kp), tr16(kp + 16 * PT)), vf, S[m] * dc, 0, 0, 0);
        }
#pragma unroll
        for (int mt = 0; mt < 2; ++mt)
#pragma unroll
            for (int r = 0; r < 4; ++r) { const float q2 = row16_sum(o[mt][r] * o[mt][r]);
                if (c == 0) *(LAS float*)(lds + O_SSQ + ((16 * mt + 4 * g + r) * 8 + wave) * 4) = q2; }
        WG_BAR();
        if (ch < 7) p2_prepare(ldn, d0, lane);
#pragma unroll
        for (int mt = 0; mt < 2; ++mt)
#pragma unroll
            for (int r = 0; r < 4; ++r) { const int t = 16 * mt + 4 * g + r;
                const f32x4 p0 = *(const LAS f32x4*)(lds + O_SSQ + t * 32), p1 = *(const LAS f32x4*)(lds + O_SSQ + t * 32 + 16);
                const float tot = ((p0[0] + p0[1]) + (p0[2] + p0[3])) + ((p1[0] + p1[1]) + (p1[2] + p1[3]));
                const float rstd = __builtin_amdgcn_rsqf(tot * (1.0f / 128.0f) + EPS);
                const float gate = ldsbf(lds + T_G + t * PQ + (d0 + c) * 2);
                stsbf(lds + T_KR + t * PQ + (d0 + c) * 2, o[mt][r] * rstd * gn * gate); }
        WG_BAR();
        *(v4u*)(MIXB + (row0 + ch * 32 + srow) * D + 512 + h * 128 + sc16 * 8) = *(const LAS v4u*)(lds + T_KR + srow * PQ + sc16 * 16);
    }
#undef P2_WRITE_RAW
#undef P2_LOAD_RAW
}

__device__ __forceinline__ void sample_load(const bf16* PROJ, const float* st_in, const int it, const int tid, f32x4 (&S)[8], v4u (&lw)[DS], v4u (&qw)[DS], u32x2 (&vw)[DS]) {
    const int dvq = tid & 31, rgp = tid >> 5, sb = it >> 2, h = it & 3;
    const size_t so = ((size_t)(sb * 4 + h) * 128 + rgp * 8) * 128 + 4 * dvq;
#pragma unroll
    for (int r = 0; r < 8; ++r) S[r] = *(const f32x4*)(st_in + so + (size_t)r * 128);
#pragma unroll
    for (int t = 0; t < DS; ++t) { const bf16* rp = PROJ + (size_t)(NTP + sb * 4 + t) * INW + h * 128;
        lw[t] = *(const v4u*)(rp + C_FH + rgp * 8); qw[t] = *(const v4u*)(rp + C_QH + rgp * 8); vw[t] = *(const u32x2*)(rp + C_IH + 4 * dvq); }
}
__device__ __forceinline__ void sample_compute(LAS unsigned char* lds, const bf16* PROJ, float* st_out, const float* onorm, bf16* MIXB, const int it, const int tid,
                                               f32x4 (&S)[8], const v4u (&lw)[DS], const v4u (&qw)[DS], const u32x2 (&vw)[DS]) {
    const int lane = tid & 63, wave = __builtin_amdgcn_readfirstlane(tid >> 6), dvq = tid & 31, rgp = tid >> 5;
    const int sb = it >> 2, h = it & 3;
    const size_t so = ((size_t)(sb * 4 + h) * 128 + rgp * 8) * 128 + 4 * dvq;
    LAS float* red = (LAS float*)lds; LAS float* osh = red + 16 * 128;
#pragma unroll
    for (int t = 0; t < DS; ++t) {
        const f32x4 v4 = (f32x4){__builtin_bit_cast(float, vw[t].x << 16), __builtin_bit_cast(float, vw[t].x & 0xffff0000u), __builtin_bit_cast(float, vw[t].y << 16), __builtin_bit_cast(float, vw[t].y & 0xffff0000u)};
        f32x4 po = (f32x4){0.f, 0.f, 0.f, 0.f};
#pragma unroll
        for (int r = 0; r < 8; ++r) { const unsigned lwd = lw[t][r >> 1], qwd = qw[t][r >> 1];
            const float lf = __builtin_bit_cast(float, (r & 1) ? (lwd & 0xffff0000u) : (lwd << 16)), q = __builtin_bit_cast(float, (r & 1) ? (qwd & 0xffff0000u) : (qwd << 16));
            const float f = __builtin_amdgcn_exp2f(lf), k = 1.0f - f;
            S[r] = S[r] * f + v4 * k; po += S[r] * q; }
        *(LAS f32x4*)(red + (t * 16 + rgp) * 128 + 4 * dvq) = po;
    }
#pragma unroll
    for (int r = 0; r < 8; ++r) *(f32x4*)(st_out + so + (size_t)r * 128) = S[r];
    WG_BAR();
    { const int t = tid >> 7, e = tid & 127; float a = 0.f;
#pragma unroll
      for (int j = 0; j < 16; ++j) a += red[(t * 16 + j) * 128 + e];
      osh[t * 128 + e] = a; }
    WG_BAR();
    if (wave < DS) { const int t = wave; const float a = osh[t * 128 + lane], b2 = osh[t * 128 + 64 + lane];
        const float rstd = __builtin_amdgcn_rsqf(wave_sum(a * a + b2 * b2) * (1.0f / 128.0f) + EPS);
        const size_t m = (size_t)NTP + sb * 4 + t; const bf16* gp = PROJ + m * INW + C_GH + h * 128;
        MIXB[m * D + 512 + h * 128 + lane] = (bf16)pkb1(a * rstd * onorm[lane] * bf2f(gp[lane]));
        MIXB[m * D + 512 + h * 128 + 64 + lane] = (bf16)pkb1(b2 * rstd * onorm[64 + lane] * bf2f(gp[64 + lane])); }
    WG_BAR();
}
}

namespace sg {
typedef short bf16x8 __attribute__((ext_vector_type(8)));
typedef unsigned u32x2 __attribute__((ext_vector_type(2)));
constexpr int CP = 1040, A_OFF = 0, B_OFF = 32 * CP, RED_OFF = B_OFF;
__device__ __forceinline__ void load_chunk(v4u (&r)[12], const bf16* A, const bf16* Bt, const int K, const int ntn, const int it, const int ch, const int tid) {
    const int tm = it / ntn, tn = it % ntn, row = tid >> 6, c16 = tid & 63;
    const bf16* ap = A + (size_t)(tm * 32 + row) * K + ch * 512 + c16 * 8;
    const bf16* bp = Bt + (size_t)(tn * 64 + row) * K + ch * 512 + c16 * 8;
#pragma unroll
    for (int i = 0; i < 4; ++i) r[i] = *(const v4u*)(ap + (size_t)(8 * i) * K);
#pragma unroll
    for (int i = 0; i < 8; ++i) r[4 + i] = *(const v4u*)(bp + (size_t)(8 * i) * K);
}
__device__ __forceinline__ void store_chunk(LAS unsigned char* lds, const v4u (&r)[12], const int tid) {
    const int row = tid >> 6, c16 = tid & 63;
#pragma unroll
    for (int i = 0; i < 4; ++i) *(LAS v4u*)(lds + A_OFF + (row + 8 * i) * CP + c16 * 16) = r[i];
#pragma unroll
    for (int i = 0; i < 8; ++i) *(LAS v4u*)(lds + B_OFF + (row + 8 * i) * CP + c16 * 16) = r[4 + i];
}
__device__ __forceinline__ void finish_tile(LAS unsigned char* lds, f32x4 (&acc)[2][2], const int ntn, const int it, const int kind, bf16* xb, float* ssq_w, const float pre_ssq, bf16* U,
                                            const int tid, const int c, const int g, const int sub, const int kq) {
    const int tm = it / ntn, tn = it % ntn;
    LAS float* red = (LAS float*)(lds + RED_OFF);
#pragma unroll
    for (int i = 0; i < 2; ++i)
#pragma unroll
        for (int j = 0; j < 2; ++j)
#pragma unroll
            for (int r = 0; r < 4; ++r) { red[(kq * 32 + 16 * i + 4 * g + r) * 64 + sub * 32 + 16 * j + c] = acc[i][j][r]; acc[i][j][r] = 0.f; }
    WG_BAR();
    const int row = tid >> 4, cq = tid & 15;
    f32x4 v = *(const LAS f32x4*)(red + row * 64 + 4 * cq);
#pragma unroll
    for (int q = 1; q < 4; ++q) v += *(const LAS f32x4*)(red + (q * 32 + row) * 64 + 4 * cq);
    const size_t grow = (size_t)NTP + tm * 32 + row; const int gcol = tn * 64 + 4 * cq;
    if (kind == 1) {
        float p = pre_ssq;
        p += __shfl_xor(p, 1); p += __shfl_xor(p, 2); p += __shfl_xor(p, 4); p += __shfl_xor(p, 8);
        const float rstd = __builtin_amdgcn_rsqf(p * (1.0f / 1024.0f) + EPS);
        f32x4 u;
#pragma unroll
        for (int e = 0; e < 4; ++e) { const float a = fmaxf(v[e] * rstd, 0.f); u[e] = a * a; }
        u32x2 w; w.x = pkb(u[0], u[1]); w.y = pkb(u[2], u[3]); *(u32x2*)(U + grow * FF + gcol) = w;
    } else {
        const u32x2 xo = *(const u32x2*)(xb + grow * D + gcol);
        const f32x4 x = (f32x4){__builtin_bit_cast(float, xo.x << 16), __builtin_bit_cast(float, xo.x & 0xffff0000u), __builtin_bit_cast(float, xo.y << 16), __builtin_bit_cast(float, xo.y & 0xffff0000u)} + v;
        u32x2 w; w.x = pkb(x[0], x[1]); w.y = pkb(x[2], x[3]); *(u32x2*)(xb + grow * D + gcol) = w;
        float ss = (x[0] * x[0] + x[1] * x[1]) + (x[2] * x[2] + x[3] * x[3]);
        ss += __shfl_xor(ss, 1); ss += __shfl_xor(ss, 2); ss += __shfl_xor(ss, 4); ss += __shfl_xor(ss, 8);
        if (cq == 0) ssq_w[grow * 16 + tn] = ss;
    }
    WG_BAR();
}
__device__ __forceinline__ void stream(LAS unsigned char* lds, const bf16* A, const bf16* Bt, const int K, const int ntn, const int first0, const int stride, const int nit, const int j0, const int j1, const int kind,
                                       bf16* xb, float* ssq_w, const float* ssq_r, bf16* U, const int tid) {
    const int lane = tid & 63, wave = __builtin_amdgcn_readfirstlane(tid >> 6), c = lane & 15, g = lane >> 4, sub = wave & 1, kq = wave >> 1;
    if (first0 >= nit) return;
    const int nch = K >> 9;
    const int nall = (nit - first0 + stride - 1) / stride;
    const int je = j1 < nall ? j1 : nall; if (j0 >= je) return;
    const int first = first0 + j0 * stride, Q = (je - j0) * nch;
    f32x4 acc[2][2];
#pragma unroll
    for (int i = 0; i < 2; ++i)
#pragma unroll
        for (int j = 0; j < 2; ++j) acc[i][j] = (f32x4){0.f, 0.f, 0.f, 0.f};
    v4u r[12];
    load_chunk(r, A, Bt, K, ntn, first, 0, tid);
    float pre = 0.f;
    const LAS unsigned char* ard = lds + A_OFF + c * CP + (kq * 128 + 8 * g) * 2;
    const LAS unsigned char* brd = lds + B_OFF + (sub * 32 + c) * CP + (kq * 128 + 8 * g) * 2;
    for (int q = 0; q < Q; ++q) {
        const int ti = q / nch, ch = q % nch, it = first + ti * stride;
        store_chunk(lds, r, tid);
        if (ch == 0 && kind == 1) pre = ssq_r[((size_t)NTP + (it / ntn) * 32 + (tid >> 4)) * 16 + (tid & 15)];
        WG_BAR();
        if (q + 1 < Q) { const int t1 = (q + 1) / nch; load_chunk(r, A, Bt, K, ntn, first + t1 * stride, (q + 1) % nch, tid); }
#pragma unroll
        for (int u = 0; u < 4; ++u) {
            const bf16x8 a0 = *(const LAS bf16x8*)(ard + 64 * u), a1 = *(const LAS bf16x8*)(ard + 16 * CP + 64 * u), b0 = *(const LAS bf16x8*)(brd + 64 * u), b1 = *(const LAS bf16x8*)(brd + 16 * CP + 64 * u);
            acc[0][0] = __builtin_amdgcn_mfma_f32_16x16x32_bf16(a0, b0, acc[0][0], 0, 0, 0); acc[0][1] = __builtin_amdgcn_mfma_f32_16x16x32_bf16(a0, b1, acc[0][1], 0, 0, 0);
            acc[1][0] = __builtin_amdgcn_mfma_f32_16x16x32_bf16(a1, b0, acc[1][0], 0, 0, 0); acc[1][1] = __builtin_amdgcn_mfma_f32_16x16x32_bf16(a1, b1, acc[1][1], 0, 0, 0);
        }
        WG_BAR();
        if (ch == nch - 1) finish_tile(lds, acc, ntn, it, kind, xb, ssq_w, pre, U, tid, c, g, sub, kq);
    }
}
}

__global__ void __launch_bounds__(NWAVES * 64, 2) mk_fwd(Args args) {
    extern __shared__ __attribute__((aligned(16))) unsigned char lds_raw[];
    LAS unsigned char* lds = (LAS unsigned char*)lds_raw;
    volatile LAS unsigned* MISC = (volatile LAS unsigned*)(lds + MISC_OFF);
    const int tid = threadIdx.x, lane = tid & 63, wave = __builtin_amdgcn_readfirstlane(tid >> 6);
    const int G = gridDim.x; const int bx = blockIdx.x; const int vcu = (G % 8 == 0) ? (bx % 8) * (G / 8) + bx / 8 : bx;
    unsigned char* ws = args.ws;
    gu32* ctl = (gu32*)(ws + WS_CTL);
    for (int u = tid; u < (LDS_BYTES - LDSCTL_OFF) / 4; u += NWAVES * 64) ((LAS unsigned*)(lds + LDSCTL_OFF))[u] = 0u;
    __syncthreads();
    const int lo = args.ph_lo, hi = args.ph_hi;
    XcdBarrier bar; bar.bar = (unsigned*)(ctl + CW_BAR); bar.x = 0; bar.st = nullptr;
    bar = xcd_barrier_post((unsigned*)(ctl + CW_BAR), MISC + 8);
    XcdBarrier barS = xcd_barrier_post((unsigned*)(ctl + CW_BAR) + XCD_BAR_WORDS, MISC + 12);
#define IN(k) (lo <= (k) && (k) < hi)
#define SEAM(k) do { if (IN(k) && IN((k) + 1)) xcd_barrier(bar); } while (0)

    if (IN(0)) { phase_prologue(args, lds, vcu, G, wave, lane, tid); if (IN(1)) xcd_arrive(bar); }

    for (int ph = (lo > 1 ? lo : 1); ph < (hi < 15 ? hi : 15); ++ph) {
        const int l = (ph - 1) / 7, k = (ph - 1) % 7;
        if (k == 1) {
            int tid_a = tid; asm volatile("" : "+v"(tid_a));
            const bf16* PRJ = (const bf16*)(ws + WS_PROJ); bf16* MX = (bf16*)(ws + WS_MIX); bf16* MXS = (bf16*)(ws + WS_MIXS) - (size_t)NTP * D;
            const float* st_in = args.in[4] + (size_t)l * 8388608; float* st_out = args.out + OFF_NSS + (size_t)l * 8388608; const float* onorm = args.in[9] + l * 128;
            for (int it = vcu; it < 256; it += G) hg::pass1_item(lds + RING_OFF, PRJ, (float*)(ws + WS_HG), (float*)(ws + WS_HG + 16 * MiB), it, tid_a);
            xcd_arrive(bar);
            att::run<5>(lds + RING_OFF, PRJ, args.in[2] + (size_t)l * 2097152, args.in[3] + (size_t)l * 2097152, args.in[7] + l * 8, MX, MXS, vcu, G, 768, tid_a);
            xcd_wait(bar);
            { int tid_c = tid; asm volatile("" : "+v"(tid_c));
              hg::combine_phase((float*)(ws + WS_HG), (const float*)(ws + WS_HG + 16 * MiB), args.out + OFF_NSP + (size_t)l * 262144, vcu * (NWAVES * 64) + tid_c, G * NWAVES * 64); }
            xcd_arrive(bar);
            { int tid_s = tid; asm volatile("" : "+v"(tid_s));
              f32x4 SA[8], SB[8]; v4u lwA[DS], qwA[DS], lwB[DS], qwB[DS]; hg::u32x2 vwA[DS], vwB[DS];
              for (int sa = vcu; sa < 512; sa += 2 * G) {
                  const int sb2 = sa + G;
                  hg::sample_load(PRJ, st_in, sa, tid_s, SA, lwA, qwA, vwA);
                  hg::sample_load(PRJ, st_in, sb2 < 512 ? sb2 : 511, tid_s, SB, lwB, qwB, vwB);
                  hg::sample_compute(lds + RING_OFF, PRJ, st_out, onorm, MXS, sa, tid_s, SA, lwA, qwA, vwA);
                  if (sb2 < 512) hg::sample_compute(lds + RING_OFF, PRJ, st_out, onorm, MXS, sb2, tid_s, SB, lwB, qwB, vwB);
              } }
            xcd_wait(bar);
            { int tid_p = tid; asm volatile("" : "+v"(tid_p));
              for (int it = vcu; it < 256; it += G) hg::pass2_item(lds + RING_OFF, PRJ, (const float*)(ws + WS_HG), onorm, MX, it, tid_p); }
            if (IN(ph + 2) && IN(ph + 3)) xcd_barrier(bar);
            continue;
        }
        if (k == 2 || k == 3) continue;
        bf16* XB = (bf16*)(ws + WS_XB); bf16* PROJ = (bf16*)(ws + WS_PROJ); bf16* MIXB = (bf16*)(ws + WS_MIX); bf16* UB = (bf16*)(ws + WS_U);
        pg8::Gemm g; pg8::EpiAny E{0, l, ws, args.out, args.in[0], args.in[1], WS_ROT, WS_LB, WS_SSQ, SSQ_STRIDE, WS_PROJ, WS_XB, WS_U, OFF_NKP, OFF_NVP, OFF_NKS, OFF_NVS};
        if (k == 0)      { g = pg8::Gemm{XB, (const bf16*)(ws + WS_WIN) + (size_t)l * INW * D, M, INW, D}; E.kind = 0; }
        else if (k == 4) { g = pg8::Gemm{MIXB, (const bf16*)(ws + WS_WO) + (size_t)l * D * D, NTP, D, D}; E.kind = 2; }
        else if (k == 5) { g = pg8::Gemm{XB, (const bf16*)(ws + WS_WUP) + (size_t)l * FF * D, NTP, FF, D}; E.kind = 1; }
        else             { g = pg8::Gemm{UB, (const bf16*)(ws + WS_WDN) + (size_t)l * D * FF, NTP, D, FF}; E.kind = 3; }
        pg8::StaticOrder S; S.init(g.M, g.N, G, bx);
        int tid_o = tid; asm volatile("" : "+v"(tid_o));
        const int ntn = g.N >> 6, nit = 16 * ntn, npre = (k == 5) ? (vcu & 3) : (k >= 4) ? (vcu & 1) : 0;
        float* ssq_w = (float*)(ws + WS_SSQ + (size_t)(2 * l + (k == 4 ? 1 : 2)) * SSQ_STRIDE);
        const float* ssq_r = (const float*)(ws + WS_SSQ + (size_t)(2 * l + 1) * SSQ_STRIDE);
        const int NGWf = G * NWAVES, f_lo = (l == 0) ? I_IN : PER_L + I_IN, f_hi = (l == 0) ? PER_L + I_IN : 2 * PER_L, f_n = (f_hi - f_lo + NGWf - 1) / NGWf, fgrp = vcu % 3;
        const int f_pre = (f_n * (fgrp + 1) + 2) / 3, c_pre = (l == 1) ? (fgrp + 1 < CACHE_ITERS ? fgrp + 1 : CACHE_ITERS) : 0, c_n = (l == 1) ? CACHE_ITERS : 0;
        if (k == 0) { const int lane_o = tid_o & 63;
            convert_weights(args, lds, vcu * NWAVES + wave, NGWf, f_lo, f_hi, 0, f_pre, wave, lane_o);
            copy_caches(args, vcu * (NWAVES * 64) + tid_o, G * NWAVES * 64, 0, c_pre);
            if (IN(ph - 1)) { xcd_wait(bar); if (l > 0) xcd_wait(barS); } else __syncthreads(); }
        if (k >= 4 && npre > 0) { int tid_s = tid; asm volatile("" : "+v"(tid_s));
            if (k > 4) xcd_wait(barS);
            sg::stream(lds + RING_OFF, k == 4 ? (const bf16*)(ws + WS_MIXS) : g.A + (size_t)NTP * g.K, g.Bt, g.K, ntn, vcu, G, nit, 0, npre, k == 5 ? 1 : 2, XB, ssq_w, ssq_r, UB, tid_s); }
        if (k > 4) xcd_wait(bar);
        pg8::gemm_phase<pg8::EpiAny, pg8::StaticOrder, true, true>(lds + RING_OFF, g, S, E, tid_o);
        if (k == 0) {
            int tid_f = tid; asm volatile("" : "+v"(tid_f)); const int lane_f = tid_f & 63;
            if (IN(ph + 1)) xcd_arrive(bar);
            convert_weights(args, lds, vcu * NWAVES + wave, NGWf, f_lo, f_hi, f_pre, f_n, wave, lane_f);
            copy_caches(args, vcu * (NWAVES * 64) + tid_f, G * NWAVES * 64, c_pre, c_n);
            if (IN(ph + 1)) xcd_wait(bar);
            continue;
        }
        xcd_arrive(bar);
        { int tid_s = tid; asm volatile("" : "+v"(tid_s));
            if (k > 4 && npre == 0) xcd_wait(barS);
            sg::stream(lds + RING_OFF, k == 4 ? (const bf16*)(ws + WS_MIXS) : g.A + (size_t)NTP * g.K, g.Bt, g.K, ntn, vcu, G, nit, npre, 1 << 20, k == 5 ? 1 : 2, XB, ssq_w, ssq_r, UB, tid_s);
            xcd_arrive(barS); }
        if (k == 6 && l + 1 == DEPTH) { xcd_wait(bar); xcd_wait(barS); }
    }
    if (IN(15)) phase_final_norm(args, vcu, G, wave, lane);
#undef IN
#undef SEAM
}

extern "C" void kernel_launch(void* const* d_in, const int* in_sizes, int n_in, void* d_out, int out_size, void* d_ws, size_t ws_size, hipStream_t stream) {
    static int grid = 0;
    if (grid == 0) {
        if (n_in != 15 || in_sizes[0] != NTP * D || (size_t)out_size != OUT_TOTAL || ws_size < WS_END) {
            fprintf(stderr, "kernel_launch: unexpected shapes (n_in %d, in0 %d, out %d, ws %zu)\n", n_in, n_in > 0 ? in_sizes[0] : -1, out_size, ws_size); grid = -1; return; }
        int dev = 0, cus = 0, per_cu = 0;
        if (hipGetDevice(&dev) != hipSuccess || hipDeviceGetAttribute(&cus, hipDeviceAttributeMultiprocessorCount, dev) != hipSuccess) { grid = -1; return; }
        if (hipFuncSetAttribute((const void*)mk_fwd, hipFuncAttributeMaxDynamicSharedMemorySize, LDS_BYTES) != hipSuccess) { fprintf(stderr, "kernel_launch: hipFuncSetAttribute failed\n"); grid = -1; return; }
        if (hipOccupancyMaxActiveBlocksPerMultiprocessor(&per_cu, (const void*)mk_fwd, NWAVES * 64, LDS_BYTES) != hipSuccess || per_cu < 1) { fprintf(stderr, "kernel_launch: occupancy query says %d\n", per_cu); }
        (void)hipGetLastError();
        grid = cus;
    }
    if (grid < 0) return;
    (void)hipMemsetAsync((char*)d_ws + WS_CTL, 0, CTL_ZERO_BYTES, stream);
    Args a{};
    for (int i = 0; i < 15; ++i) a.in[i] = (const float*)d_in[i];
    a.out = (float*)d_out; a.ws = (unsigned char*)d_ws;
    for (int j = 0; j < 8; ++j) a.invf[j] = pow(500000.0, -(double)j / 8.0);
    auto run = [&](int lo, int hi) { a.ph_lo = lo; a.ph_hi = hi; hipLaunchKernelGGL(mk_fwd, dim3(grid), dim3(NWAVES * 64), LDS_BYTES, stream, a); };
#ifdef PROBE_PREFIX
    run(0, PROBE_PREFIX);
    (void)hipMemsetAsync((char*)d_ws + WS_CTL, 0, CTL_ZERO_BYTES, stream);
#endif
    run(0, 16);
}
```

Measured before the change: 1.076 ms.

## Fuse final norm into last down-GEMM and rebalance weight conversion and cache copies

Several changes land together. The final RMSNorm is fused into the last down-projection epilogue through cross-workgroup slot reductions and counters, which removes a separate phase. The up-projection's per-row norm scaling moves into the residual epilogue by prescaling the accumulator and storing the scale in LDS. Rotary coefficient loads in the input epilogue are software-pipelined. The decode-sample up-projection uses a dedicated tile path with a remapped tile order. The HGRN combine and sample phases are reordered, and down-projection weight conversion and cache copies are redistributed, some onto lightly loaded CUs. These changes add spin-wait synchronisation and extra LDS and workspace use, and they risk numerical drift from the prescale and reciprocal.

```diff
diff --git a/kernel.hip b/kernel.hip
--- a/kernel.hip
+++ b/kernel.hip
@@ -47,16 +47,26 @@
     for (int i = 0; i < 8; ++i) { float s = (p[i][0] + p[i][1]) + (p[i][2] + p[i][3]); s += __shfl_xor(s, 16); s += __shfl_xor(s, 32); rs[i] = __builtin_amdgcn_rsqf(s * (1.0f / 1024.0f) + RMS_EPS); }
 }
 
+__device__ __forceinline__ void row_msq8(const float* ssq, int row0, int fq, float (&rs)[8]) {
+    f32x4 p[8];
+#pragma unroll
+    for (int i = 0; i < 8; ++i) p[i] = *(const f32x4*)(ssq + (size_t)(row0 + (i >> 2) * HALF + (i & 3) * 16) * 16 + 4 * fq);
+#pragma unroll
+    for (int i = 0; i < 8; ++i) { float s = (p[i][0] + p[i][1]) + (p[i][2] + p[i][3]); s += __shfl_xor(s, 16); s += __shfl_xor(s, 32); rs[i] = s * (1.0f / 1024.0f) + RMS_EPS; }
+}
+
 struct EpiIn {
     static constexpr bool PERM = true, AFTER_DRAIN = false;
     __device__ __forceinline__ bool perm() const { return true; }
     bf16_t* P; const float* ssq; const float* rot; const float* lb;
     float* nk_p; float* nv_p; float* nk_s; float* nv_s;
-    __device__ __forceinline__ void row_part(const f32x4& a00, const f32x4& a01, const f32x4& a10, const f32x4& a11, int row, int pn, int type, bool rotw, int colw, int fq, const float r) const {
-        f32x4 cs[4];
-        if (rotw) { const int pidx = row < NTOK_P ? (row & 4095) : 4096 + ((row - NTOK_P) & 3);
-#pragma unroll
-            for (int i = 0; i < 4; ++i) cs[i] = *(const f32x4*)(rot + (size_t)pidx * 16 + 4 * i); }
+    __device__ __forceinline__ void rot_load(f32x4 (&cs)[4], int row) const {
+        const int pidx = row < NTOK_P ? (row & 4095) : 4096 + ((row - NTOK_P) & 3);
+#pragma unroll
+        for (int i = 0; i < 4; ++i) cs[i] = *(const f32x4*)(rot + (size_t)pidx * 16 + 4 * i);
+    }
+    __device__ __forceinline__ void row_part(const f32x4& a00, const f32x4& a01, const f32x4& a10, const f32x4& a11, int row, int pn, int type, bool rotw, int colw, int fq, const float r,
+                                             const f32x4 (&cs)[4]) const {
 #pragma unroll
         for (int bj = 0; bj < 2; ++bj) {
             float v[8];
@@ -100,24 +110,31 @@
         if (pn < 2) type = 0; else if (pn == 2) type = 1; else if (pn < 5) type = 2; else if (pn < 7) type = 3; else if (pn < 9) type = 4; else type = 2;
         const bool rotw = ((wc & 1) == 0) && (type <= 1);
         float rs[8]; row_rstd8(ssq, row0, fq, rs);
-#define EPIIN_ROW(ai, m) row_part(acc[ai][0][m][0], acc[ai][0][m][1], acc[ai][1][m][0], acc[ai][1][m][1], row0 + (ai) * HALF + (m) * 16, pn, type, rotw, colw, fq, rs[(ai) * 4 + (m)])
-        EPIIN_ROW(0, 0); EPIIN_ROW(0, 1); EPIIN_ROW(0, 2); EPIIN_ROW(0, 3); EPIIN_ROW(1, 0); EPIIN_ROW(1, 1); EPIIN_ROW(1, 2); EPIIN_ROW(1, 3);
+        f32x4 csA[4], csB[4];
+#pragma unroll
+        for (int i = 0; i < 4; ++i) { csA[i] = (f32x4){0.f, 0.f, 0.f, 0.f}; csB[i] = csA[i]; }
+#define EPIIN_RW(ai, m) (row0 + (ai) * HALF + (m) * 16)
+#define EPIIN_ROW(ai, m, cur, nxt, nai, nm) do { if (rotw && (nai) < 2) rot_load(nxt, EPIIN_RW(nai, nm)); \
+        row_part(acc[ai][0][m][0], acc[ai][0][m][1], acc[ai][1][m][0], acc[ai][1][m][1], EPIIN_RW(ai, m), pn, type, rotw, colw, fq, rs[(ai) * 4 + (m)], cur); } while (0)
+        if (rotw) rot_load(csA, EPIIN_RW(0, 0));
+        EPIIN_ROW(0, 0, csA, csB, 0, 1); EPIIN_ROW(0, 1, csB, csA, 0, 2); EPIIN_ROW(0, 2, csA, csB, 0, 3); EPIIN_ROW(0, 3, csB, csA, 1, 0);
+        EPIIN_ROW(1, 0, csA, csB, 1, 1); EPIIN_ROW(1, 1, csB, csA, 1, 2); EPIIN_ROW(1, 2, csA, csB, 1, 3); EPIIN_ROW(1, 3, csB, csA, 2, 0);
 #undef EPIIN_ROW
+#undef EPIIN_RW
     }
 };
 struct EpiUp {
     static constexpr bool PERM = true, AFTER_DRAIN = false;
     __device__ __forceinline__ bool perm() const { return true; }
-    bf16_t* O; int ldc; const float* ssq;
+    bf16_t* O; int ldc;
     __device__ __forceinline__ void operator()(const f32x4 (&acc)[2][2][4][2], const Unit& u, int wr, int wc, int fr, int fq) const {
         const int row0 = u.pm * BM + wr * 64 + fr, col0 = u.pn * BM + wc * 32 + 8 * fq;
-        float rs[8]; row_rstd8(ssq, row0, fq, rs);
 #pragma unroll
         for (int ai = 0; ai < 2; ++ai)
 #pragma unroll
-            for (int m = 0; m < 4; ++m) { bf16_t* rowp = O + (size_t)(row0 + ai * HALF + m * 16) * ldc + col0; const float r = rs[ai * 4 + m];
-#pragma unroll
-                for (int bj = 0; bj < 2; ++bj) { f32x4 v0 = acc[ai][bj][m][0] * r, v1 = acc[ai][bj][m][1] * r;
+            for (int m = 0; m < 4; ++m) { bf16_t* rowp = O + (size_t)(row0 + ai * HALF + m * 16) * ldc + col0;
+#pragma unroll
+                for (int bj = 0; bj < 2; ++bj) { f32x4 v0 = acc[ai][bj][m][0], v1 = acc[ai][bj][m][1];
 #pragma unroll
                     for (int e = 0; e < 4; ++e) { const float a = fmaxf(v0[e], 0.f), b = fmaxf(v1[e], 0.f); v0[e] = a * a; v1[e] = b * b; }
                     u32x4 w; w.x = cvt_pk_bf16(v0[0], v0[1]); w.y = cvt_pk_bf16(v0[2], v0[3]); w.z = cvt_pk_bf16(v1[0], v1[1]); w.w = cvt_pk_bf16(v1[2], v1[3]);
@@ -128,6 +145,7 @@
     static constexpr bool PERM = true, AFTER_DRAIN = false;
     __device__ __forceinline__ bool perm() const { return true; }
     bf16_t* xb; float* ssq;
+    const float* ssq_mid; PG8_LAS float* vt;
     __device__ __forceinline__ void init(f32x4 (&acc)[2][2][4][2], const Unit& u, int wr, int wc, int fr, int fq) const {
         const int row0 = u.pm * BM + wr * 64 + fr, col0 = u.pn * BM + wc * 32 + 8 * fq;
 #pragma unroll
@@ -138,6 +156,16 @@
                 for (int bj = 0; bj < 2; ++bj) { const u32x4 w = *(const u32x4*)(xb + (size_t)(row0 + ai * HALF + m * 16) * 1024 + col0 + bj * HALF);
                     acc[ai][bj][m][0] = (f32x4){__builtin_bit_cast(float, w.x << 16), __builtin_bit_cast(float, w.x & 0xffff0000u), __builtin_bit_cast(float, w.y << 16), __builtin_bit_cast(float, w.y & 0xffff0000u)};
                     acc[ai][bj][m][1] = (f32x4){__builtin_bit_cast(float, w.z << 16), __builtin_bit_cast(float, w.z & 0xffff0000u), __builtin_bit_cast(float, w.w << 16), __builtin_bit_cast(float, w.w & 0xffff0000u)}; }
+        if (vt) {
+            float v[8]; row_msq8(ssq_mid, row0, fq, v);
+#pragma unroll
+            for (int ai = 0; ai < 2; ++ai)
+#pragma unroll
+                for (int m = 0; m < 4; ++m) {
+#pragma unroll
+                    for (int bj = 0; bj < 2; ++bj) { acc[ai][bj][m][0] *= v[ai * 4 + m]; acc[ai][bj][m][1] *= v[ai * 4 + m]; }
+                    if (fq == 0) vt[(wr * 4 + wc) * 128 + ai * 64 + m * 16 + fr] = v[ai * 4 + m]; }
+        }
     }
     __device__ __forceinline__ void operator()(const f32x4 (&acc)[2][2][4][2], const Unit& u, int wr, int wc, int fr, int fq) const {
         const int row0 = u.pm * BM + wr * 64 + fr, col0 = u.pn * BM + wc * 32 + 8 * fq;
@@ -146,9 +174,10 @@
 #pragma unroll
             for (int m = 0; m < 4; ++m) {
                 const int row = row0 + ai * HALF + m * 16; float ss = 0.f;
+                const float r2 = vt ? __builtin_amdgcn_rcpf(vt[(wr * 4 + wc) * 128 + ai * 64 + m * 16 + fr]) : 1.0f;
 #pragma unroll
                 for (int bj = 0; bj < 2; ++bj) {
-                    const f32x4 x0 = acc[ai][bj][m][0], x1 = acc[ai][bj][m][1];
+                    const f32x4 x0 = acc[ai][bj][m][0] * r2, x1 = acc[ai][bj][m][1] * r2;
                     ss += ((x0[0] * x0[0] + x0[1] * x0[1]) + (x0[2] * x0[2] + x0[3] * x0[3])) + ((x1[0] * x1[0] + x1[1] * x1[1]) + (x1[2] * x1[2] + x1[3] * x1[3]));
                     u32x4 w; w.x = cvt_pk_bf16(x0[0], x0[1]); w.y = cvt_pk_bf16(x0[2], x0[3]); w.z = cvt_pk_bf16(x1[0], x1[1]); w.w = cvt_pk_bf16(x1[2], x1[3]);
                     *(u32x4*)(xb + (size_t)row * 1024 + col0 + bj * HALF) = w;
@@ -158,15 +187,63 @@
             }
     }
 };
+struct EpiFinal {
+    float* out; const float* gain; float* slots; unsigned* cnt; unsigned* tmo; PG8_LAS unsigned char* sp;
+    const PG8_LAS float* vt;
+    __device__ __forceinline__ void operator()(const f32x4 (&acc)[2][2][4][2], const Unit& u, int wr, int wc, int fr, int fq) const {
+        const int wid = wr * 4 + wc, lane = fq * 16 + fr, col0 = u.pn * BM + wc * 32 + 8 * fq;
+        PG8_LAS float* P = (PG8_LAS float*)sp; PG8_LAS float* S = P + 1024; PG8_LAS unsigned* flag = (PG8_LAS unsigned*)(S + 256);
+#pragma unroll
+        for (int ai = 0; ai < 2; ++ai)
+#pragma unroll
+            for (int m = 0; m < 4; ++m) { float ss = 0.f; const float r2 = __builtin_amdgcn_rcpf(vt[wid * 128 + ai * 64 + m * 16 + fr]);
+#pragma unroll
+                for (int bj = 0; bj < 2; ++bj) { const f32x4 x0 = acc[ai][bj][m][0], x1 = acc[ai][bj][m][1];
+                    ss += ((x0[0] * x0[0] + x0[1] * x0[1]) + (x0[2] * x0[2] + x0[3] * x0[3])) + ((x1[0] * x1[0] + x1[1] * x1[1]) + (x1[2] * x1[2] + x1[3] * x1[3])); }
+                ss *= r2 * r2;
+                ss += __shfl_xor(ss, 16); ss += __shfl_xor(ss, 32);
+                if (fq == 0) P[(ai * HALF + wr * 64 + m * 16 + fr) * 4 + wc] = ss; }
+        asm volatile("s_waitcnt lgkmcnt(0)" ::: "memory"); __builtin_amdgcn_s_barrier(); asm volatile("" ::: "memory");
+        const int row = wid * 32 + (lane & 31);
+        if (lane < 32) { const f32x4 p = *(const PG8_LAS f32x4*)(P + row * 4);
+            __hip_atomic_store(slots + (size_t)(u.pm * BM + row) * 4 + u.pn, (p[0] + p[1]) + (p[2] + p[3]), __ATOMIC_RELAXED, __HIP_MEMORY_SCOPE_AGENT); }
+        asm volatile("s_waitcnt vmcnt(0)" ::: "memory");
+        if (lane == 0) __hip_atomic_fetch_add(cnt + 64 * u.pm, 1u, __ATOMIC_RELAXED, __HIP_MEMORY_SCOPE_AGENT);
+        if (wid == 0) {
+            unsigned spins = 0; bool dead = false;
+            while ((unsigned)__builtin_amdgcn_readfirstlane(__hip_atomic_load(cnt + 64 * u.pm, __ATOMIC_RELAXED, __HIP_MEMORY_SCOPE_AGENT)) < 32u) {
+                if (++spins > (1u << 20)) { dead = true; if (lane == 0) __hip_atomic_store(tmo, 1u, __ATOMIC_RELAXED, __HIP_MEMORY_SCOPE_AGENT); break; }
+                __builtin_amdgcn_s_sleep(2); }
+            __builtin_amdgcn_fence(__ATOMIC_ACQUIRE, "agent");
+            if (lane == 0) flag[0] = dead ? 1u : 0u;
+        }
+        asm volatile("s_waitcnt vmcnt(0) lgkmcnt(0)" ::: "memory"); __builtin_amdgcn_s_barrier(); asm volatile("" ::: "memory");
+        if (lane < 32) { const float* sl = slots + (size_t)(u.pm * BM + row) * 4; float t = 0.f;
+#pragma unroll
+            for (int q = 0; q < 4; ++q) t += __hip_atomic_load(sl + q, __ATOMIC_RELAXED, __HIP_MEMORY_SCOPE_AGENT);
+            S[row] = __builtin_amdgcn_rsqf(t * (1.0f / 1024.0f) + RMS_EPS); }
+        asm volatile("s_waitcnt lgkmcnt(0)" ::: "memory"); __builtin_amdgcn_s_barrier(); asm volatile("" ::: "memory");
+        f32x4 gv[2][2];
+#pragma unroll
+        for (int bj = 0; bj < 2; ++bj) { gv[bj][0] = *(const f32x4*)(gain + col0 + bj * HALF); gv[bj][1] = *(const f32x4*)(gain + col0 + bj * HALF + 4); }
+#pragma unroll
+        for (int ai = 0; ai < 2; ++ai)
+#pragma unroll
+            for (int m = 0; m < 4; ++m) { const int r = ai * HALF + wr * 64 + m * 16 + fr; const float rstd = S[r] * __builtin_amdgcn_rcpf(vt[wid * 128 + ai * 64 + m * 16 + fr]); float* yp = out + (size_t)(u.pm * BM + r) * 1024 + col0;
+#pragma unroll
+                for (int bj = 0; bj < 2; ++bj) { *(f32x4*)(yp + bj * HALF) = acc[ai][bj][m][0] * rstd * gv[bj][0]; *(f32x4*)(yp + bj * HALF + 4) = acc[ai][bj][m][1] * rstd * gv[bj][1]; } }
+    }
+};
 struct EpiAny {
     static constexpr bool AFTER_DRAIN = false;
     int kind, l;
     unsigned char* ws; float* out; const float* x_p; const float* x_s;
     size_t o_rot, o_lb, o_ssq, ssq_stride, o_proj, o_xb, o_u;
     size_t f_nkp, f_nvp, f_nks, f_nvs;
+    const float* fgain; size_t o_fslot; int cw_fcnt; PG8_LAS unsigned char* sp;
     __device__ __forceinline__ bool perm() const { return true; }
     __device__ __forceinline__ void init(f32x4 (&acc)[2][2][4][2], const Unit& u, int wr, int wc, int fr, int fq) const {
-        if (kind >= 2) { EpiRes E{(bf16_t*)(ws + o_xb), nullptr}; E.init(acc, u, wr, wc, fr, fq); }
+        if (kind >= 2) { EpiRes E{(bf16_t*)(ws + o_xb), nullptr, (const float*)(ws + o_ssq + (size_t)(2 * l + 1) * ssq_stride), kind >= 3 ? (PG8_LAS float*)(sp + 6144) : nullptr}; E.init(acc, u, wr, wc, fr, fq); }
         else {
 #pragma unroll
             for (int a = 0; a < 2; ++a)
@@ -181,8 +258,9 @@
     __device__ __forceinline__ void operator()(const f32x4 (&acc)[2][2][4][2], const Unit& u, int wr, int wc, int fr, int fq) const {
         if (kind == 0) { EpiIn E{(bf16_t*)(ws + o_proj), (const float*)(ws + o_ssq + (size_t)(2 * l) * ssq_stride), (const float*)(ws + o_rot), (const float*)(ws + o_lb) + l * 512,
                                  out + f_nkp + (size_t)l * 65536, out + f_nvp + (size_t)l * 65536, out + f_nks + (size_t)l * 2097152, out + f_nvs + (size_t)l * 2097152}; E(acc, u, wr, wc, fr, fq); }
-        else if (kind == 1) { EpiUp E{(bf16_t*)(ws + o_u), 4096, (const float*)(ws + o_ssq + (size_t)(2 * l + 1) * ssq_stride)}; E(acc, u, wr, wc, fr, fq); }
-        else { EpiRes E{(bf16_t*)(ws + o_xb), (float*)(ws + o_ssq + (size_t)(2 * l + (kind == 2 ? 1 : 2)) * ssq_stride)}; E(acc, u, wr, wc, fr, fq); }
+        else if (kind == 1) { EpiUp E{(bf16_t*)(ws + o_u), 4096}; E(acc, u, wr, wc, fr, fq); }
+        else if (kind == 5) { EpiFinal E{out, fgain, (float*)(ws + o_fslot), (unsigned*)ws + cw_fcnt, (unsigned*)ws, sp, (const PG8_LAS float*)(sp + 6144)}; E(acc, u, wr, wc, fr, fq); }
+        else { EpiRes E{(bf16_t*)(ws + o_xb), (float*)(ws + o_ssq + (size_t)(2 * l + (kind == 2 ? 1 : 2)) * ssq_stride), nullptr, kind == 3 ? (PG8_LAS float*)(sp + 6144) : nullptr}; E(acc, u, wr, wc, fr, fq); }
     }
 };
 
@@ -275,7 +353,9 @@
             }
         }
         if constexpr (ALIGN_EPI) { if (wr == 0) PG8_BAR; }
-        if constexpr (!Epi::AFTER_DRAIN) { E(acc, cur, wr, wc, fr, fq); S.done(cur); }
+        if constexpr (!Epi::AFTER_DRAIN) {
+            int l2; asm volatile("v_mbcnt_lo_u32_b32 %0, -1, 0\n\tv_mbcnt_hi_u32_b32 %0, -1, %0" : "=&v"(l2));
+            E(acc, cur, wr, wc, l2 & 15, l2 >> 4); S.done(cur); }
         if (!has_next) break;
         E.init(acc, nxt, wr, wc, fr, fq);
         cur = nxt; cA = nA; cB = nB; ++ui;
@@ -332,7 +412,8 @@
 constexpr size_t OFF_Y = 0, OFF_NKP = (size_t)M * D, OFF_NVP = OFF_NKP + 131072, OFF_NSP = OFF_NVP + 131072, OFF_NKS = OFF_NSP + 524288,
                  OFF_NVS = OFF_NKS + 4194304, OFF_NSS = OFF_NVS + 4194304, OUT_TOTAL = OFF_NSS + 16777216;
 constexpr size_t MiB = 1u << 20;
-constexpr size_t WS_CTL = 0, CTL_ZERO_BYTES = 64 * 1024;
+constexpr size_t WS_CTL = 0, CTL_ZERO_BYTES = 96 * 1024;
+constexpr int CW_FNP = 16384, CW_FNS = 20480;
 constexpr size_t WS_ROT = 1 * MiB;
 constexpr size_t WS_LB = 1 * MiB + 512 * 1024;
 constexpr size_t WS_SSQ = 2 * MiB, SSQ_STRIDE = 1310720;
@@ -340,11 +421,11 @@
 constexpr size_t WS_XB = 57 * MiB;
 constexpr size_t WS_HG = 90 * MiB;
 constexpr size_t WS_BIG = 107 * MiB;
-constexpr size_t WS_PROJ = WS_BIG, WS_MIX = 198 * MiB, WS_U = WS_BIG, WS_MIXS = 239 * MiB, WS_END = 240 * MiB;
+constexpr size_t WS_PROJ = WS_BIG, WS_MIX = 198 * MiB, WS_U = WS_BIG, WS_MIXS = 239 * MiB, WS_FSL = 240 * MiB, WS_FSLS = WS_FSL + 256 * 1024, WS_END = 241 * MiB;
 static_assert(WS_SSQ + 5 * SSQ_STRIDE <= WS_WIN && WS_PROJ + (size_t)M * INW * 2 <= WS_MIX && WS_MIX + (size_t)M * D * 2 <= WS_MIXS && WS_U + (size_t)M * FF * 2 <= WS_MIXS && WS_MIXS + (size_t)NTS * D * 2 <= WS_END, "ws map");
 static_assert(WS_WIN + (size_t)DEPTH * INW * D * 2 <= WS_WO && WS_XB + (size_t)M * D * 2 <= WS_HG, "ws map 2");
 
-constexpr int RING_OFF = 0, RING_BYTES = 131072, LDSCTL_OFF = RING_BYTES, MISC_OFF = LDSCTL_OFF + 320, LDS_BYTES = 147456;
+constexpr int RING_OFF = 0, RING_BYTES = 131072, LDSCTL_OFF = RING_BYTES, MISC_OFF = LDSCTL_OFF + 320, FIN_OFF = LDSCTL_OFF + 512, LDS_BYTES = 147456;
 
 #define GAS __attribute__((address_space(1)))
 #define LAS __attribute__((address_space(3)))
@@ -460,11 +541,12 @@
 }
 
 constexpr int I_IN = (D / 64) * (INW / 32), I_O = (D / 64) * (D / 32), I_UP = (D / 64) * (FF / 32), I_DN = (FF / 64) * (D / 32), PER_L = I_IN + I_O + I_UP + I_DN;
-__device__ __forceinline__ void convert_weights(const Args& a, LAS unsigned char* lds, int gw, int NGW, int lo, int hi, int i0, int i1, int wave, int lane) {
+__device__ __forceinline__ void convert_weights(const Args& a, LAS unsigned char* lds, int gw, int NGW, int lo, int hi, int i0, int i1, int wave, int lane, int hole_lo = 1 << 30, int hole_len = 0) {
     unsigned char* ws = a.ws;
     LAS float* scr = (LAS float*)(lds + RING_OFF + wave * 16384);
     for (int i = i0; i < i1; ++i) {
-        const int it = lo + gw + i * NGW; if (it >= hi) break;
+        int it = lo + gw + i * NGW; if (it >= hole_lo) it += hole_len;
+        if (it >= hi) break;
         const int l = it / PER_L; int r = it % PER_L;
         if (r < I_IN) { p0_transpose_item(a.in[6] + (size_t)l * D * INW, D, INW, (bf16*)(ws + WS_WIN) + (size_t)l * INW * D, a.in[5] + l * D, scr, r, lane); continue; } r -= I_IN;
         if (r < I_O)  { p0_transpose_item(a.in[10] + (size_t)l * D * D, D, D, (bf16*)(ws + WS_WO) + (size_t)l * D * D, nullptr, scr, r, lane); continue; } r -= I_O;
@@ -747,24 +829,25 @@
         }
         WG_BAR();
     }
-    float* U = USEG + (size_t)it * 16384;
-#pragma unroll
-    for (int m = 0; m < 8; ++m)
-#pragma unroll
-        for (int r = 0; r < 4; ++r) U[(size_t)(16 * m + 4 * g + r) * 128 + d0 + c] = S[m][r];
+    bf16* U = (bf16*)USEG + (size_t)it * 16384;
+#pragma unroll
+    for (int m = 0; m < 8; ++m) { u32x2 w; w.x = pkb(S[m][0], S[m][1]); w.y = pkb(S[m][2], S[m][3]); *(u32x2*)(U + ((wave * 8 + m) * 64 + lane) * 4) = w; }
     if (g == 0) DSEG[(size_t)it * 128 + d0 + c] = __builtin_amdgcn_exp2f(logD);
 }
 
 __device__ __forceinline__ void combine_phase(float* USEG, const float* DSEG, float* ns_p, int gt, int NGT) {
-    for (int e = gt; e < 16 * 16384; e += NGT) {
-        const int chain = e >> 14, idx = e & 16383, dk = idx >> 7;
-        float u[16], dcy[16];
-#pragma unroll
-        for (int sg = 0; sg < 16; ++sg) { u[sg] = USEG[((size_t)(chain * 16 + sg) << 14) + idx]; dcy[sg] = DSEG[(size_t)(chain * 16 + sg) * 128 + dk]; }
-        float S = 0.f;
-#pragma unroll
-        for (int sg = 0; sg < 16; ++sg) { USEG[((size_t)(chain * 16 + sg) << 14) + idx] = S; S = dcy[sg] * S + u[sg]; }
-        ns_p[(size_t)chain * 16384 + idx] = S;
+    unsigned* U32 = (unsigned*)USEG;
+    for (int p = gt; p < 16 * 8192; p += NGT) {
+        const int chain = p >> 13, q = p & 8191, e = 2 * q, r0 = e & 3, ln = (e >> 2) & 63, m = (e >> 8) & 7, wv = e >> 11;
+        const int dk = 16 * m + 4 * (ln >> 4) + r0, dv = 16 * wv + (ln & 15);
+        unsigned u[16]; float d0[16], d1[16];
+#pragma unroll
+        for (int sg = 0; sg < 16; ++sg) { u[sg] = U32[((size_t)(chain * 16 + sg) << 13) + q]; d0[sg] = DSEG[(size_t)(chain * 16 + sg) * 128 + dk]; d1[sg] = DSEG[(size_t)(chain * 16 + sg) * 128 + dk + 1]; }
+        float S0 = 0.f, S1 = 0.f;
+#pragma unroll
+        for (int sg = 0; sg < 16; ++sg) { U32[((size_t)(chain * 16 + sg) << 13) + q] = pkb(S0, S1);
+            S0 = d0[sg] * S0 + __builtin_bit_cast(float, u[sg] << 16); S1 = d1[sg] * S1 + __builtin_bit_cast(float, u[sg] & 0xffff0000u); }
+        ns_p[(size_t)chain * 16384 + dk * 128 + dv] = S0; ns_p[(size_t)chain * 16384 + (dk + 1) * 128 + dv] = S1;
     }
 }
 
@@ -792,11 +875,10 @@
     const bf16* gl = PROJ + (row0 + srow) * INW + h * 128 + sc16 * 8;
     v4u rq = *(const v4u*)(gl + C_QH), rl = *(const v4u*)(gl + C_FH), rv = *(const v4u*)(gl + C_IH), rg = *(const v4u*)(gl + C_GH);
     f32x4 S[8];
-    { const float* U = USEG + (size_t)it * 16384;
-#pragma unroll
-      for (int m = 0; m < 8; ++m)
-#pragma unroll
-          for (int r = 0; r < 4; ++r) S[m][r] = U[(size_t)(16 * m + 4 * g + r) * 128 + d0 + c]; }
+    { const bf16* U = (const bf16*)USEG + (size_t)it * 16384;
+#pragma unroll
+      for (int m = 0; m < 8; ++m) { const u32x2 w = *(const u32x2*)(U + ((wave * 8 + m) * 64 + lane) * 4);
+          S[m] = (f32x4){__builtin_bit_cast(float, w.x << 16), __builtin_bit_cast(float, w.x & 0xffff0000u), __builtin_bit_cast(float, w.y << 16), __builtin_bit_cast(float, w.y & 0xffff0000u)}; } }
     const float gn = onorm[d0 + c];
 #define P2_WRITE_RAW(base) do { *(LAS v4u*)((base) + T_Q + srow * PQ + sc16 * 16) = rq; *(LAS v4u*)((base) + T_LF + srow * PT + sc16 * 16) = rl; \
         *(LAS v4u*)((base) + T_V + srow * PT + sc16 * 16) = rv; *(LAS v4u*)((base) + T_G + srow * PQ + sc16 * 16) = rg; } while (0)
@@ -937,8 +1019,9 @@
 #pragma unroll
     for (int i = 0; i < 8; ++i) *(LAS v4u*)(lds + B_OFF + (row + 8 * i) * CP + c16 * 16) = r[4 + i];
 }
+struct FinalArgs { float* out; const float* gain; float* slots; unsigned* cnt; unsigned* tmo; };
 __device__ __forceinline__ void finish_tile(LAS unsigned char* lds, f32x4 (&acc)[2][2], const int ntn, const int it, const int kind, bf16* xb, float* ssq_w, const float pre_ssq, bf16* U,
-                                            const int tid, const int c, const int g, const int sub, const int kq) {
+                                            const int tid, const int c, const int g, const int sub, const int kq, const FinalArgs& fa, const bool scaled) {
     const int tm = it / ntn, tn = it % ntn;
     LAS float* red = (LAS float*)(lds + RED_OFF);
 #pragma unroll
@@ -953,26 +1036,45 @@
 #pragma unroll
     for (int q = 1; q < 4; ++q) v += *(const LAS f32x4*)(red + (q * 32 + row) * 64 + 4 * cq);
     const size_t grow = (size_t)NTP + tm * 32 + row; const int gcol = tn * 64 + 4 * cq;
-    if (kind == 1) {
-        float p = pre_ssq;
-        p += __shfl_xor(p, 1); p += __shfl_xor(p, 2); p += __shfl_xor(p, 4); p += __shfl_xor(p, 8);
-        const float rstd = __builtin_amdgcn_rsqf(p * (1.0f / 1024.0f) + EPS);
-        f32x4 u;
-#pragma unroll
-        for (int e = 0; e < 4; ++e) { const float a = fmaxf(v[e] * rstd, 0.f); u[e] = a * a; }
-        u32x2 w; w.x = pkb(u[0], u[1]); w.y = pkb(u[2], u[3]); *(u32x2*)(U + grow * FF + gcol) = w;
-    } else {
+    {
+        if (scaled) {
+            float p = pre_ssq;
+            p += __shfl_xor(p, 1); p += __shfl_xor(p, 2); p += __shfl_xor(p, 4); p += __shfl_xor(p, 8);
+            v *= __builtin_amdgcn_rcpf(p * (1.0f / 1024.0f) + EPS);
+        }
         const u32x2 xo = *(const u32x2*)(xb + grow * D + gcol);
         const f32x4 x = (f32x4){__builtin_bit_cast(float, xo.x << 16), __builtin_bit_cast(float, xo.x & 0xffff0000u), __builtin_bit_cast(float, xo.y << 16), __builtin_bit_cast(float, xo.y & 0xffff0000u)} + v;
-        u32x2 w; w.x = pkb(x[0], x[1]); w.y = pkb(x[2], x[3]); *(u32x2*)(xb + grow * D + gcol) = w;
         float ss = (x[0] * x[0] + x[1] * x[1]) + (x[2] * x[2] + x[3] * x[3]);
         ss += __shfl_xor(ss, 1); ss += __shfl_xor(ss, 2); ss += __shfl_xor(ss, 4); ss += __shfl_xor(ss, 8);
-        if (cq == 0) ssq_w[grow * 16 + tn] = ss;
+        if (kind != 4) {
+            u32x2 w; w.x = pkb(x[0], x[1]); w.y = pkb(x[2], x[3]); *(u32x2*)(xb + grow * D + gcol) = w;
+            if (cq == 0) ssq_w[grow * 16 + tn] = ss;
+        } else {
+            float* sl = fa.slots + ((size_t)tm * 32 + row) * 16;
+            if (cq == 0) __hip_atomic_store(sl + tn, ss, __ATOMIC_RELAXED, __HIP_MEMORY_SCOPE_AGENT);
+            asm volatile("s_waitcnt vmcnt(0)" ::: "memory");
+            WG_BAR();
+            const int wave = __builtin_amdgcn_readfirstlane(tid >> 6);
+            if (wave == 0) {
+                if ((tid & 63) == 0) __hip_atomic_fetch_add(fa.cnt + 64 * tm, 1u, __ATOMIC_RELAXED, __HIP_MEMORY_SCOPE_AGENT);
+                unsigned spins = 0;
+                while ((unsigned)__builtin_amdgcn_readfirstlane(__hip_atomic_load(fa.cnt + 64 * tm, __ATOMIC_RELAXED, __HIP_MEMORY_SCOPE_AGENT)) < (unsigned)ntn) {
+                    if (++spins > (1u << 20)) { if ((tid & 63) == 0) __hip_atomic_store(fa.tmo, 1u, __ATOMIC_RELAXED, __HIP_MEMORY_SCOPE_AGENT); break; }
+                    __builtin_amdgcn_s_sleep(2); }
+                __builtin_amdgcn_fence(__ATOMIC_ACQUIRE, "agent");
+                asm volatile("s_waitcnt vmcnt(0)" ::: "memory");
+            }
+            WG_BAR();
+            float t = __hip_atomic_load(sl + cq, __ATOMIC_RELAXED, __HIP_MEMORY_SCOPE_AGENT);
+            t += __shfl_xor(t, 1); t += __shfl_xor(t, 2); t += __shfl_xor(t, 4); t += __shfl_xor(t, 8);
+            const float rstd = __builtin_amdgcn_rsqf(t * (1.0f / 1024.0f) + EPS);
+            *(f32x4*)(fa.out + grow * D + gcol) = x * rstd * *(const f32x4*)(fa.gain + gcol);
+        }
     }
     WG_BAR();
 }
 __device__ __forceinline__ void stream(LAS unsigned char* lds, const bf16* A, const bf16* Bt, const int K, const int ntn, const int first0, const int stride, const int nit, const int j0, const int j1, const int kind,
-                                       bf16* xb, float* ssq_w, const float* ssq_r, bf16* U, const int tid) {
+                                       bf16* xb, float* ssq_w, const float* ssq_r, bf16* U, const int tid, const FinalArgs& fa, const bool scaled) {
     const int lane = tid & 63, wave = __builtin_amdgcn_readfirstlane(tid >> 6), c = lane & 15, g = lane >> 4, sub = wave & 1, kq = wave >> 1;
     if (first0 >= nit) return;
     const int nch = K >> 9;
@@ -992,7 +1094,7 @@
     for (int q = 0; q < Q; ++q) {
         const int ti = q / nch, ch = q % nch, it = first + ti * stride;
         store_chunk(lds, r, tid);
-        if (ch == 0 && kind == 1) pre = ssq_r[((size_t)NTP + (it / ntn) * 32 + (tid >> 4)) * 16 + (tid & 15)];
+        if (ch == 0 && scaled) pre = ssq_r[((size_t)NTP + (it / ntn) * 32 + (tid >> 4)) * 16 + (tid & 15)];
         WG_BAR();
         if (q + 1 < Q) { const int t1 = (q + 1) / nch; load_chunk(r, A, Bt, K, ntn, first + t1 * stride, (q + 1) % nch, tid); }
 #pragma unroll
@@ -1002,8 +1104,68 @@
             acc[1][0] = __builtin_amdgcn_mfma_f32_16x16x32_bf16(a1, b0, acc[1][0], 0, 0, 0); acc[1][1] = __builtin_amdgcn_mfma_f32_16x16x32_bf16(a1, b1, acc[1][1], 0, 0, 0);
         }
         WG_BAR();
-        if (ch == nch - 1) finish_tile(lds, acc, ntn, it, kind, xb, ssq_w, pre, U, tid, c, g, sub, kq);
-    }
+        if (ch == nch - 1) finish_tile(lds, acc, ntn, it, kind, xb, ssq_w, pre, U, tid, c, g, sub, kq, fa, scaled);
+    }
+}
+constexpr int UP_P = 528, UP_A = 0, UP_B = 128 * UP_P, UP_SP = 68;
+__device__ __forceinline__ void up_load(v4u (&r)[12], const bf16* A, const bf16* Bt, const int tm, const int tn, const int ch, const int tid) {
+    const int row = tid >> 5, seg = tid & 31;
+    const bf16* ap = A + (size_t)(tm * 128 + row) * D + ch * 256 + seg * 8;
+    const bf16* bp = Bt + (size_t)(tn * 64 + row) * D + ch * 256 + seg * 8;
+#pragma unroll
+    for (int i = 0; i < 8; ++i) r[i] = *(const v4u*)(ap + (size_t)(16 * i) * D);
+#pragma unroll
+    for (int i = 0; i < 4; ++i) r[8 + i] = *(const v4u*)(bp + (size_t)(16 * i) * D);
+}
+__device__ __forceinline__ void up_store(LAS unsigned char* lds, const v4u (&r)[12], const int tid) {
+    const int row = tid >> 5, seg = tid & 31;
+#pragma unroll
+    for (int i = 0; i < 8; ++i) *(LAS v4u*)(lds + UP_A + (row + 16 * i) * UP_P + seg * 16) = r[i];
+#pragma unroll
+    for (int i = 0; i < 4; ++i) *(LAS v4u*)(lds + UP_B + (row + 16 * i) * UP_P + seg * 16) = r[8 + i];
+}
+__device__ __forceinline__ void up_tile(LAS unsigned char* lds, const bf16* A, const bf16* Bt, const float* ssq_r, bf16* U, const int it, const int tid) {
+    const int lane = tid & 63, wave = __builtin_amdgcn_readfirstlane(tid >> 6), c = lane & 15, g = lane >> 4, sub = wave & 1, rg = wave >> 1;
+    const int tm = it >> 6, tn = it & 63;
+    const int orow = tid >> 2, oq = tid & 3;
+    const size_t grow = (size_t)NTP + tm * 128 + orow;
+    f32x4 acc[2][2];
+#pragma unroll
+    for (int i = 0; i < 2; ++i)
+#pragma unroll
+        for (int j = 0; j < 2; ++j) acc[i][j] = (f32x4){0.f, 0.f, 0.f, 0.f};
+    v4u r[12];
+    up_load(r, A, Bt, tm, tn, 0, tid);
+    const LAS unsigned char* ard = lds + UP_A + (32 * rg + c) * UP_P + 16 * g;
+    const LAS unsigned char* brd = lds + UP_B + (32 * sub + c) * UP_P + 16 * g;
+    for (int ch = 0; ch < 4; ++ch) {
+        up_store(lds, r, tid);
+        WG_BAR();
+        if (ch < 3) up_load(r, A, Bt, tm, tn, ch + 1, tid);
+#pragma unroll
+        for (int u = 0; u < 8; ++u) {
+            const bf16x8 a0 = *(const LAS bf16x8*)(ard + 64 * u), a1 = *(const LAS bf16x8*)(ard + 16 * UP_P + 64 * u), b0 = *(const LAS bf16x8*)(brd + 64 * u), b1 = *(const LAS bf16x8*)(brd + 16 * UP_P + 64 * u);
+            acc[0][0] = __builtin_amdgcn_mfma_f32_16x16x32_bf16(a0, b0, acc[0][0], 0, 0, 0); acc[0][1] = __builtin_amdgcn_mfma_f32_16x16x32_bf16(a0, b1, acc[0][1], 0, 0, 0);
+            acc[1][0] = __builtin_amdgcn_mfma_f32_16x16x32_bf16(a1, b0, acc[1][0], 0, 0, 0); acc[1][1] = __builtin_amdgcn_mfma_f32_16x16x32_bf16(a1, b1, acc[1][1], 0, 0, 0);
+        }
+        WG_BAR();
+    }
+    LAS float* S = (LAS float*)lds;
+#pragma unroll
+    for (int i = 0; i < 2; ++i)
+#pragma unroll
+        for (int j = 0; j < 2; ++j)
+#pragma unroll
+            for (int q = 0; q < 4; ++q) { const float a = fmaxf(acc[i][j][q], 0.f); S[(32 * rg + 16 * i + 4 * g + q) * UP_SP + 32 * sub + 16 * j + c] = a * a; }
+    WG_BAR();
+    const LAS float* sp = S + orow * UP_SP + 16 * oq;
+    const f32x4 s0 = *(const LAS f32x4*)sp, s1 = *(const LAS f32x4*)(sp + 4), s2 = *(const LAS f32x4*)(sp + 8), s3 = *(const LAS f32x4*)(sp + 12);
+    v4u w0, w1;
+    w0.x = pkb(s0[0], s0[1]); w0.y = pkb(s0[2], s0[3]); w0.z = pkb(s1[0], s1[1]); w0.w = pkb(s1[2], s1[3]);
+    w1.x = pkb(s2[0], s2[1]); w1.y = pkb(s2[2], s2[3]); w1.z = pkb(s3[0], s3[1]); w1.w = pkb(s3[2], s3[3]);
+    bf16* up = U + grow * FF + tn * 64 + 16 * oq;
+    *(v4u*)up = w0; *(v4u*)(up + 8) = w1;
+    WG_BAR();
 }
 }
 
@@ -1011,11 +1173,12 @@
     extern __shared__ __attribute__((aligned(16))) unsigned char lds_raw[];
     LAS unsigned char* lds = (LAS unsigned char*)lds_raw;
     volatile LAS unsigned* MISC = (volatile LAS unsigned*)(lds + MISC_OFF);
-    const int tid = threadIdx.x, lane = tid & 63, wave = __builtin_amdgcn_readfirstlane(tid >> 6);
+    const int tid0 = threadIdx.x, wave = __builtin_amdgcn_readfirstlane(tid0 >> 6);
+#define FRESH_TID(name) int name; asm volatile("v_mbcnt_lo_u32_b32 %0, -1, 0\n\tv_mbcnt_hi_u32_b32 %0, -1, %0\n\tv_lshl_or_b32 %0, %1, 6, %0" : "=&v"(name) : "s"(wave))
     const int G = gridDim.x; const int bx = blockIdx.x; const int vcu = (G % 8 == 0) ? (bx % 8) * (G / 8) + bx / 8 : bx;
     unsigned char* ws = args.ws;
     gu32* ctl = (gu32*)(ws + WS_CTL);
-    for (int u = tid; u < (LDS_BYTES - LDSCTL_OFF) / 4; u += NWAVES * 64) ((LAS unsigned*)(lds + LDSCTL_OFF))[u] = 0u;
+    for (int u = tid0; u < (LDS_BYTES - LDSCTL_OFF) / 4; u += NWAVES * 64) ((LAS unsigned*)(lds + LDSCTL_OFF))[u] = 0u;
     __syncthreads();
     const int lo = args.ph_lo, hi = args.ph_hi;
     XcdBarrier bar; bar.bar = (unsigned*)(ctl + CW_BAR); bar.x = 0; bar.st = nullptr;
@@ -1024,75 +1187,96 @@
 #define IN(k) (lo <= (k) && (k) < hi)
 #define SEAM(k) do { if (IN(k) && IN((k) + 1)) xcd_barrier(bar); } while (0)
 
-    if (IN(0)) { phase_prologue(args, lds, vcu, G, wave, lane, tid); if (IN(1)) xcd_arrive(bar); }
+    if (IN(0)) { FRESH_TID(tid_q); phase_prologue(args, lds, vcu, G, wave, tid_q & 63, tid_q); if (IN(1)) xcd_arrive(bar); }
 
     for (int ph = (lo > 1 ? lo : 1); ph < (hi < 15 ? hi : 15); ++ph) {
         const int l = (ph - 1) / 7, k = (ph - 1) % 7;
         if (k == 1) {
-            int tid_a = tid; asm volatile("" : "+v"(tid_a));
+            FRESH_TID(tid_a);
             const bf16* PRJ = (const bf16*)(ws + WS_PROJ); bf16* MX = (bf16*)(ws + WS_MIX); bf16* MXS = (bf16*)(ws + WS_MIXS) - (size_t)NTP * D;
             const float* st_in = args.in[4] + (size_t)l * 8388608; float* st_out = args.out + OFF_NSS + (size_t)l * 8388608; const float* onorm = args.in[9] + l * 128;
             for (int it = vcu; it < 256; it += G) hg::pass1_item(lds + RING_OFF, PRJ, (float*)(ws + WS_HG), (float*)(ws + WS_HG + 16 * MiB), it, tid_a);
             xcd_arrive(bar);
-            att::run<5>(lds + RING_OFF, PRJ, args.in[2] + (size_t)l * 2097152, args.in[3] + (size_t)l * 2097152, args.in[7] + l * 8, MX, MXS, vcu, G, 768, tid_a);
+            const int mgrp = vcu & 1;
+#pragma nounroll
+            for (int stage = 0; stage < 2; ++stage) {
+                if ((stage ^ mgrp) == 0) { FRESH_TID(tid_b);
+                    att::run<5>(lds + RING_OFF, PRJ, args.in[2] + (size_t)l * 2097152, args.in[3] + (size_t)l * 2097152, args.in[7] + l * 8, MX, MXS, vcu, G, 768, tid_b);
+                } else { FRESH_TID(tid_s);
+                    f32x4 SA[8], SB[8]; v4u lwA[DS], qwA[DS], lwB[DS], qwB[DS]; hg::u32x2 vwA[DS], vwB[DS];
+                    for (int sa = vcu; sa < 512; sa += 2 * G) {
+                        const int sb2 = sa + G;
+                        hg::sample_load(PRJ, st_in, sa, tid_s, SA, lwA, qwA, vwA);
+                        hg::sample_load(PRJ, st_in, sb2 < 512 ? sb2 : 511, tid_s, SB, lwB, qwB, vwB);
+                        hg::sample_compute(lds + RING_OFF, PRJ, st_out, onorm, MXS, sa, tid_s, SA, lwA, qwA, vwA);
+                        if (sb2 < 512) hg::sample_compute(lds + RING_OFF, PRJ, st_out, onorm, MXS, sb2, tid_s, SB, lwB, qwB, vwB);
+                    } }
+                if (stage == 0) {
+                    xcd_wait(bar);
+                    { FRESH_TID(tid_c);
+                      hg::combine_phase((float*)(ws + WS_HG), (const float*)(ws + WS_HG + 16 * MiB), args.out + OFF_NSP + (size_t)l * 262144, vcu * (NWAVES * 64) + tid_c, G * NWAVES * 64); }
+                    xcd_arrive(bar);
+                }
+            }
             xcd_wait(bar);
-            { int tid_c = tid; asm volatile("" : "+v"(tid_c));
-              hg::combine_phase((float*)(ws + WS_HG), (const float*)(ws + WS_HG + 16 * MiB), args.out + OFF_NSP + (size_t)l * 262144, vcu * (NWAVES * 64) + tid_c, G * NWAVES * 64); }
-            xcd_arrive(bar);
-            { int tid_s = tid; asm volatile("" : "+v"(tid_s));
-              f32x4 SA[8], SB[8]; v4u lwA[DS], qwA[DS], lwB[DS], qwB[DS]; hg::u32x2 vwA[DS], vwB[DS];
-              for (int sa = vcu; sa < 512; sa += 2 * G) {
-                  const int sb2 = sa + G;
-                  hg::sample_load(PRJ, st_in, sa, tid_s, SA, lwA, qwA, vwA);
-                  hg::sample_load(PRJ, st_in, sb2 < 512 ? sb2 : 511, tid_s, SB, lwB, qwB, vwB);
-                  hg::sample_compute(lds + RING_OFF, PRJ, st_out, onorm, MXS, sa, tid_s, SA, lwA, qwA, vwA);
-                  if (sb2 < 512) hg::sample_compute(lds + RING_OFF, PRJ, st_out, onorm, MXS, sb2, tid_s, SB, lwB, qwB, vwB);
-              } }
-            xcd_wait(bar);
-            { int tid_p = tid; asm volatile("" : "+v"(tid_p));
+            { FRESH_TID(tid_p);
               for (int it = vcu; it < 256; it += G) hg::pass2_item(lds + RING_OFF, PRJ, (const float*)(ws + WS_HG), onorm, MX, it, tid_p); }
-            if (IN(ph + 2) && IN(ph + 3)) xcd_barrier(bar);
+            if (IN(ph + 2) && IN(ph + 3)) { xcd_arrive(bar);
+                { FRESH_TID(tid_cc);
+                  convert_weights(args, lds, vcu * NWAVES + wave, G * NWAVES, l * PER_L + I_IN + I_O + I_UP, (l + 1) * PER_L, 0, (I_DN + G * NWAVES - 1) / (G * NWAVES), wave, tid_cc & 63);
+                  if (G != 256) { const int citer = (DEPTH * DB * 2 * 3968 + 8 * G * NWAVES * 64 - 1) / (8 * G * NWAVES * 64), chalf = (citer + 1) / 2;
+                      copy_caches(args, vcu * (NWAVES * 64) + tid_cc, G * NWAVES * 64, l * chalf, (l + 1) * chalf); } }
+                xcd_wait(bar); }
             continue;
         }
         if (k == 2 || k == 3) continue;
         bf16* XB = (bf16*)(ws + WS_XB); bf16* PROJ = (bf16*)(ws + WS_PROJ); bf16* MIXB = (bf16*)(ws + WS_MIX); bf16* UB = (bf16*)(ws + WS_U);
-        pg8::Gemm g; pg8::EpiAny E{0, l, ws, args.out, args.in[0], args.in[1], WS_ROT, WS_LB, WS_SSQ, SSQ_STRIDE, WS_PROJ, WS_XB, WS_U, OFF_NKP, OFF_NVP, OFF_NKS, OFF_NVS};
+        pg8::Gemm g; pg8::EpiAny E{0, l, ws, args.out, args.in[0], args.in[1], WS_ROT, WS_LB, WS_SSQ, SSQ_STRIDE, WS_PROJ, WS_XB, WS_U, OFF_NKP, OFF_NVP, OFF_NKS, OFF_NVS, args.in[14], WS_FSL, CW_FNP, lds + FIN_OFF};
+        const bool fin = (k == 6 && l + 1 == DEPTH);
         if (k == 0)      { g = pg8::Gemm{XB, (const bf16*)(ws + WS_WIN) + (size_t)l * INW * D, M, INW, D}; E.kind = 0; }
         else if (k == 4) { g = pg8::Gemm{MIXB, (const bf16*)(ws + WS_WO) + (size_t)l * D * D, NTP, D, D}; E.kind = 2; }
         else if (k == 5) { g = pg8::Gemm{XB, (const bf16*)(ws + WS_WUP) + (size_t)l * FF * D, NTP, FF, D}; E.kind = 1; }
-        else             { g = pg8::Gemm{UB, (const bf16*)(ws + WS_WDN) + (size_t)l * D * FF, NTP, D, FF}; E.kind = 3; }
+        else             { g = pg8::Gemm{UB, (const bf16*)(ws + WS_WDN) + (size_t)l * D * FF, NTP, D, FF}; E.kind = fin ? 5 : 3; }
         pg8::StaticOrder S; S.init(g.M, g.N, G, bx);
-        int tid_o = tid; asm volatile("" : "+v"(tid_o));
-        const int ntn = g.N >> 6, nit = 16 * ntn, npre = (k == 5) ? (vcu & 3) : (k >= 4) ? (vcu & 1) : 0;
+        FRESH_TID(tid_o);
+        const int ntn = g.N >> 6, nit = 16 * ntn, npre = (k >= 4 && !fin) ? (vcu & 1) : 0;
+        const int xcd_s = vcu >> 5, loc_s = vcu & 31;
+        const int sit = (G == 256) ? ((xcd_s >> 2) * 8 + (loc_s >> 2)) * 16 + (xcd_s & 3) * 4 + (loc_s & 3) : vcu;
+        const int uit = (G == 256) ? (loc_s >> 3) * 64 + xcd_s * 8 + (loc_s & 7) : vcu;
+        const sg::FinalArgs fa{args.out, args.in[14], (float*)(ws + WS_FSLS), (unsigned*)ws + CW_FNS, (unsigned*)ws};
         float* ssq_w = (float*)(ws + WS_SSQ + (size_t)(2 * l + (k == 4 ? 1 : 2)) * SSQ_STRIDE);
         const float* ssq_r = (const float*)(ws + WS_SSQ + (size_t)(2 * l + 1) * SSQ_STRIDE);
-        const int NGWf = G * NWAVES, f_lo = (l == 0) ? I_IN : PER_L + I_IN, f_hi = (l == 0) ? PER_L + I_IN : 2 * PER_L, f_n = (f_hi - f_lo + NGWf - 1) / NGWf, fgrp = vcu % 3;
-        const int f_pre = (f_n * (fgrp + 1) + 2) / 3, c_pre = (l == 1) ? (fgrp + 1 < CACHE_ITERS ? fgrp + 1 : CACHE_ITERS) : 0, c_n = (l == 1) ? CACHE_ITERS : 0;
+        const int NGWf = G * NWAVES, f_lo = (l == 0) ? I_IN : PER_L + I_IN, f_hi = (l == 0) ? PER_L + I_IN : 2 * PER_L - I_DN, f_hole = (l == 0) ? PER_L - I_DN : (1 << 30), f_hlen = (l == 0) ? I_DN : 0;
+        const int f_n = (f_hi - f_lo - f_hlen + NGWf - 1) / NGWf, fgrp = vcu % 3;
+        const int f_pre = (f_n * fgrp + 1) / 2, c_pre = 0, c_n = 0;
+        const bool lightcu = (G == 256) && (bx >= 214);
         if (k == 0) { const int lane_o = tid_o & 63;
-            convert_weights(args, lds, vcu * NWAVES + wave, NGWf, f_lo, f_hi, 0, f_pre, wave, lane_o);
+            convert_weights(args, lds, vcu * NWAVES + wave, NGWf, f_lo, f_hi, 0, f_pre, wave, lane_o, f_hole, f_hlen);
             copy_caches(args, vcu * (NWAVES * 64) + tid_o, G * NWAVES * 64, 0, c_pre);
             if (IN(ph - 1)) { xcd_wait(bar); if (l > 0) xcd_wait(barS); } else __syncthreads(); }
-        if (k >= 4 && npre > 0) { int tid_s = tid; asm volatile("" : "+v"(tid_s));
+        if (k >= 4 && npre > 0) { FRESH_TID(tid_s);
             if (k > 4) xcd_wait(barS);
-            sg::stream(lds + RING_OFF, k == 4 ? (const bf16*)(ws + WS_MIXS) : g.A + (size_t)NTP * g.K, g.Bt, g.K, ntn, vcu, G, nit, 0, npre, k == 5 ? 1 : 2, XB, ssq_w, ssq_r, UB, tid_s); }
+            if (k == 5) { for (int it = uit; it < 256; it += G) sg::up_tile(lds + RING_OFF, XB + (size_t)NTP * D, g.Bt, ssq_r, UB, it, tid_s); }
+            else sg::stream(lds + RING_OFF, k == 4 ? (const bf16*)(ws + WS_MIXS) : g.A + (size_t)NTP * g.K, g.Bt, g.K, ntn, sit, G, nit, 0, npre, 2, XB, ssq_w, ssq_r, UB, tid_s, fa, k == 6); }
         if (k > 4) xcd_wait(bar);
         pg8::gemm_phase<pg8::EpiAny, pg8::StaticOrder, true, true>(lds + RING_OFF, g, S, E, tid_o);
         if (k == 0) {
-            int tid_f = tid; asm volatile("" : "+v"(tid_f)); const int lane_f = tid_f & 63;
+            FRESH_TID(tid_f); const int lane_f = tid_f & 63;
             if (IN(ph + 1)) xcd_arrive(bar);
-            convert_weights(args, lds, vcu * NWAVES + wave, NGWf, f_lo, f_hi, f_pre, f_n, wave, lane_f);
+            convert_weights(args, lds, vcu * NWAVES + wave, NGWf, f_lo, f_hi, f_pre, f_n, wave, lane_f, f_hole, f_hlen);
+            if (lightcu) copy_caches(args, (bx - 214) * (NWAVES * 64) + tid_f, 42 * NWAVES * 64, 6 * l, 6 * l + 6);
             copy_caches(args, vcu * (NWAVES * 64) + tid_f, G * NWAVES * 64, c_pre, c_n);
             if (IN(ph + 1)) xcd_wait(bar);
             continue;
         }
-        xcd_arrive(bar);
-        { int tid_s = tid; asm volatile("" : "+v"(tid_s));
+        if (!fin) xcd_arrive(bar);
+        { FRESH_TID(tid_s);
             if (k > 4 && npre == 0) xcd_wait(barS);
-            sg::stream(lds + RING_OFF, k == 4 ? (const bf16*)(ws + WS_MIXS) : g.A + (size_t)NTP * g.K, g.Bt, g.K, ntn, vcu, G, nit, npre, 1 << 20, k == 5 ? 1 : 2, XB, ssq_w, ssq_r, UB, tid_s);
-            xcd_arrive(barS); }
-        if (k == 6 && l + 1 == DEPTH) { xcd_wait(bar); xcd_wait(barS); }
-    }
-    if (IN(15)) phase_final_norm(args, vcu, G, wave, lane);
+            if (k == 5) { if (npre == 0) for (int it = uit; it < 256; it += G) sg::up_tile(lds + RING_OFF, XB + (size_t)NTP * D, g.Bt, ssq_r, UB, it, tid_s); }
+            else sg::stream(lds + RING_OFF, k == 4 ? (const bf16*)(ws + WS_MIXS) : g.A + (size_t)NTP * g.K, g.Bt, g.K, ntn, sit, G, nit, npre, 1 << 20, fin ? 4 : 2, XB, ssq_w, ssq_r, UB, tid_s, fa, k == 6);
+            if (!fin) xcd_arrive(barS); }
+    }
+    if (IN(15) && !IN(14)) { FRESH_TID(tid_n); phase_final_norm(args, vcu, G, wave, tid_n & 63); }
 #undef IN
 #undef SEAM
 }
```

New measurement: 1.020 ms. 1.06x faster.
